# Performance work log

Hardware: AMD Instinct MI355X
Metric: run time of the kernel (lower is better)

Reference implementation:

```python
"""One inference step of a 2-layer hybrid decoder (gated DeltaNet / DSA sparse attention, interleaved),
serving a prompt group and a sample group with the same weights.

Trunk: 16 learned meta tokens are prepended to each prompt sequence. Layer i uses mixer (i mod 2):
  even layers: gated DeltaNet (combined in-projection -> short causal depthwise conv on q/k/v ->
               per-head decay gated delta rule, chunked with per-token causality -> gated RMSNorm -> out-proj)
  odd layers : DSA sparse attention (combined in-projection -> partial rotary -> lightning indexer
               I[t,s] = sum_h w[t,h] relu(q_idx[t,h].k_idx[s]) -> per-query top-k -> gathered GQA softmax)
Each mixer and each squared-ReLU MLP is wrapped in DeepNorm post-LN: x <- LN(alpha*x + f(x)).

Inputs:
  x_prompt (BATCH, SEQ, D_MODEL); x_sample (DEC_BATCH, DEC_SEQ, D_MODEL)
  state_gdn (N_GDN_LAYERS, DEC_BATCH, GDN_V_HEADS, GDN_HEAD_K, GDN_HEAD_V)   recurrent delta-rule matrix
  state_gdn_conv (N_GDN_LAYERS, DEC_BATCH, GDN_CONV_WIDTH-1, GDN_CONV_DIM) last pre-conv q/k/v rows
  cache_k, cache_v (N_DSA_LAYERS, N_POOL, PAGE_SIZE, ATT_KV_HEADS, ATT_HEAD_DIM) paged K/V (rotary applied)
  cache_idx_k (N_DSA_LAYERS, N_POOL, PAGE_SIZE, IDX_HEAD_DIM) paged indexer keys
  page_table (DEC_BATCH, PAST_LEN // PAGE_SIZE) int32 logical -> physical page
  then weights.
Output tuple:
  y_prompt (BATCH, SEQ, D_MODEL), y_sample (DEC_BATCH, DEC_SEQ, D_MODEL),
  gdn_state_prompt (N_GDN_LAYERS, BATCH, GDN_V_HEADS, GDN_HEAD_K, GDN_HEAD_V),
  gdn_conv_prompt (N_GDN_LAYERS, BATCH, GDN_CONV_WIDTH-1, GDN_CONV_DIM),
  gdn_state_sample (N_GDN_LAYERS, DEC_BATCH, GDN_V_HEADS, GDN_HEAD_K, GDN_HEAD_V),
  gdn_conv_sample (N_GDN_LAYERS, DEC_BATCH, GDN_CONV_WIDTH-1, GDN_CONV_DIM),
  k_prompt, v_prompt (N_DSA_LAYERS, BATCH, SEQ+N_META, ATT_KV_HEADS, ATT_HEAD_DIM),
  idx_k_prompt (N_DSA_LAYERS, BATCH, SEQ+N_META, IDX_HEAD_DIM),
  k_sample, v_sample (N_DSA_LAYERS, DEC_BATCH, DEC_SEQ, ATT_KV_HEADS, ATT_HEAD_DIM),
  idx_k_sample (N_DSA_LAYERS, DEC_BATCH, DEC_SEQ, IDX_HEAD_DIM)
"""
import math
import jax, jax.numpy as jnp
from jax import lax
import numpy as np

D_MODEL = 1024
BATCH = 4
SEQ = 4096
DEPTH = 2
DEC_BATCH = 128
DEC_SEQ = 4
PAST_LEN = 2048
PAGE_SIZE = 128

N_META = 16
D_FF = 4 * D_MODEL
LN_EPS = 1e-5
DEEPNORM_ALPHA = (2 * DEPTH) ** 0.25
DEEPNORM_BETA = (8 * DEPTH) ** -0.25
N_GDN_LAYERS = (DEPTH + 1) // 2
N_DSA_LAYERS = DEPTH // 2

GDN_K_HEADS = 8
GDN_V_HEADS = 16
GDN_HEAD_K = 128
GDN_HEAD_V = 128
GDN_KEY_DIM = GDN_K_HEADS * GDN_HEAD_K
GDN_VALUE_DIM = GDN_V_HEADS * GDN_HEAD_V
GDN_CONV_DIM = 2 * GDN_KEY_DIM + GDN_VALUE_DIM
GDN_CONV_WIDTH = 4
GDN_CHUNK = 64
GDN_IN_DIM = GDN_CONV_DIM + GDN_VALUE_DIM + 2 * GDN_V_HEADS
L2_EPS = 1e-6
RMS_EPS = 1e-6

ATT_HEADS = 8
ATT_KV_HEADS = 2
ATT_HEAD_DIM = 128
IDX_HEADS = 8
IDX_HEAD_DIM = 64
TOPK_MAX = 256
Q_BLOCK = 128
ROPE_THETA = 500000.0
ATT_ROT_DIM = ATT_HEAD_DIM // 4
IDX_ROT_DIM = IDX_HEAD_DIM // 4
DSA_SIZES = (ATT_HEADS * ATT_HEAD_DIM, ATT_KV_HEADS * ATT_HEAD_DIM, ATT_KV_HEADS * ATT_HEAD_DIM,
             IDX_HEADS * IDX_HEAD_DIM, IDX_HEAD_DIM, IDX_HEADS)
DSA_IN_DIM = sum(DSA_SIZES)


F32 = jnp.float32


def _layernorm(x, g, b):
    xf = x.astype(F32)
    mu = jnp.mean(xf, -1, keepdims=True)
    var = jnp.mean(jnp.square(xf - mu), -1, keepdims=True)
    return ((xf - mu) * lax.rsqrt(var + LN_EPS) * g.astype(F32) + b.astype(F32)).astype(x.dtype)


def _l2norm(x):
    xf = x.astype(F32)
    return xf * lax.rsqrt(jnp.sum(xf * xf, -1, keepdims=True) + L2_EPS)


def _rope_partial(x, pos, rot_dim):
    half = rot_dim // 2
    inv_freq = ROPE_THETA ** (-jnp.arange(half, dtype=F32) * 2.0 / rot_dim)
    ang = pos.astype(F32)[:, None] * inv_freq[None, :]
    cos = jnp.cos(ang)[:, None, :]
    sin = jnp.sin(ang)[:, None, :]
    xf = x.astype(F32)
    x1 = xf[..., :half]
    x2 = xf[..., half:rot_dim]
    out = jnp.concatenate([x1 * cos - x2 * sin, x2 * cos + x1 * sin, xf[..., rot_dim:]], -1)
    return out.astype(x.dtype)


def _sqrelu_mlp(x, w1, w2):
    return jnp.square(jax.nn.relu(x @ w1)) @ w2


def _gdn_project(x, w_in):
    proj = x @ w_in
    c0 = GDN_CONV_DIM
    c1 = c0 + GDN_VALUE_DIM
    mixed = proj[..., :c0]
    z = proj[..., c0:c1]
    b = proj[..., c1:c1 + GDN_V_HEADS]
    a = proj[..., c1 + GDN_V_HEADS:]
    return mixed, z, b, a


def _causal_conv_silu(xp, conv_w, T):
    out = xp[:, 0:T] * conv_w[0]
    for j in range(1, GDN_CONV_WIDTH):
        out = out + xp[:, j:j + T] * conv_w[j]
    return jax.nn.silu(out)


def _gdn_heads(mixed_c, b, a, a_log, dt_bias):
    B, T, _ = mixed_c.shape
    rep = GDN_V_HEADS // GDN_K_HEADS
    q = mixed_c[..., :GDN_KEY_DIM].reshape(B, T, GDN_K_HEADS, GDN_HEAD_K)
    k = mixed_c[..., GDN_KEY_DIM:2 * GDN_KEY_DIM].reshape(B, T, GDN_K_HEADS, GDN_HEAD_K)
    v = mixed_c[..., 2 * GDN_KEY_DIM:].reshape(B, T, GDN_V_HEADS, GDN_HEAD_V).astype(F32)
    q = jnp.repeat(_l2norm(q), rep, axis=2) * (GDN_HEAD_K ** -0.5)
    k = jnp.repeat(_l2norm(k), rep, axis=2)
    beta = jax.nn.sigmoid(b.astype(F32))
    g = -jnp.exp(a_log.astype(F32)) * jax.nn.softplus(a.astype(F32) + dt_bias.astype(F32))
    return q, k, v, beta, g


def _gdn_chunked(q, k, v, beta, g, s0):
    B, T, H, _ = q.shape
    dv = v.shape[-1]
    C = GDN_CHUNK
    N = T // C

    def to_chunks(t):
        return jnp.moveaxis(t.reshape((B, N, C) + t.shape[2:]), 3, 1)

    qc, kc, vc, bc = to_chunks(q), to_chunks(k), to_chunks(v), to_chunks(beta)
    gc = jnp.cumsum(to_chunks(g), axis=-1)
    tril = jnp.tril(jnp.ones((C, C), bool))
    strict = jnp.tril(jnp.ones((C, C), bool), -1)
    diff = gc[..., :, None] - gc[..., None, :]
    decay = jnp.where(tril, jnp.exp(jnp.where(tril, diff, 0.0)), 0.0)
    kk = jnp.einsum('bhncd,bhnsd->bhncs', kc, kc)
    a_mat = jnp.where(strict, kk * decay * bc[..., :, None], 0.0)
    eye = jnp.eye(C, dtype=F32)
    rhs = jnp.concatenate([vc * bc[..., None], kc * (bc * jnp.exp(gc))[..., None]], -1)
    sol = lax.linalg.triangular_solve(eye + a_mat, rhs, left_side=True, lower=True,
                                      unit_diagonal=True)
    u = sol[..., :dv]
    w = sol[..., dv:]
    qk = jnp.einsum('bhncd,bhnsd->bhncs', qc, kc) * decay
    qg = qc * jnp.exp(gc)[..., None]
    glast = gc[..., -1]
    kd = kc * jnp.exp(glast[..., None] - gc)[..., None]

    def step(S, xs):
        u_i, w_i, qg_i, qk_i, kd_i, gl_i = xs
        v_new = u_i - jnp.einsum('bhck,bhkv->bhcv', w_i, S)
        o = jnp.einsum('bhck,bhkv->bhcv', qg_i, S) + jnp.einsum('bhcs,bhsv->bhcv', qk_i, v_new)
        S = S * jnp.exp(gl_i)[..., None, None] + jnp.einsum('bhck,bhcv->bhkv', kd_i, v_new)
        return S, o

    xs = tuple(jnp.moveaxis(t, 2, 0) for t in (u, w, qg, qk, kd, glast))
    s_final, o = lax.scan(step, s0, xs)
    o = jnp.moveaxis(o, 0, 2).reshape(B, H, T, dv).transpose(0, 2, 1, 3)
    return o, s_final


def _gdn_output(o, z, norm_w, w_out, dtype):
    B, T = o.shape[:2]
    on = o * lax.rsqrt(jnp.mean(o * o, -1, keepdims=True) + RMS_EPS) * norm_w.astype(F32)
    zf = z.astype(F32).reshape(B, T, GDN_V_HEADS, GDN_HEAD_V)
    out = (on * jax.nn.silu(zf)).reshape(B, T, GDN_VALUE_DIM).astype(dtype)
    return out @ w_out


def _gdn_prompt(x, w_in, conv_w, a_log, dt_bias, norm_w, w_out):
    B, L, _ = x.shape
    mixed, z, b, a = _gdn_project(x, w_in)
    xp = jnp.concatenate([jnp.zeros((B, GDN_CONV_WIDTH - 1, GDN_CONV_DIM), mixed.dtype), mixed], 1)
    conv_tail = xp[:, -(GDN_CONV_WIDTH - 1):]
    q, k, v, beta, g = _gdn_heads(_causal_conv_silu(xp, conv_w, L), b, a, a_log, dt_bias)
    n_pad = (-N_META) % GDN_CHUNK
    n_tail = (-(n_pad + L)) % GDN_CHUNK

    def padt(t):
        return jnp.pad(t, ((0, 0), (n_pad, n_tail)) + ((0, 0),) * (t.ndim - 2))

    s0 = jnp.zeros((B, GDN_V_HEADS, GDN_HEAD_K, GDN_HEAD_V), F32)
    o, s_final = _gdn_chunked(padt(q), padt(k), padt(v), padt(beta), padt(g), s0)
    o = o[:, n_pad:n_pad + L]
    return _gdn_output(o, z, norm_w, w_out, x.dtype), s_final, conv_tail


def _gdn_sample(x, state, conv_state, w_in, conv_w, a_log, dt_bias, norm_w, w_out):
    B, T, _ = x.shape
    mixed, z, b, a = _gdn_project(x, w_in)
    xp = jnp.concatenate([conv_state.astype(mixed.dtype), mixed], 1)
    conv_new = xp[:, -(GDN_CONV_WIDTH - 1):]
    q, k, v, beta, g = _gdn_heads(_causal_conv_silu(xp, conv_w, T), b, a, a_log, dt_bias)

    def step(S, xs):
        q_t, k_t, v_t, b_t, g_t = xs
        S = S * jnp.exp(g_t)[..., None, None]
        delta = (v_t - jnp.einsum('bhk,bhkv->bhv', k_t, S)) * b_t[..., None]
        S = S + jnp.einsum('bhk,bhv->bhkv', k_t, delta)
        return S, jnp.einsum('bhk,bhkv->bhv', q_t, S)

    xs = tuple(jnp.moveaxis(t, 1, 0) for t in (q, k, v, beta, g))
    s_new, o = lax.scan(step, state.astype(F32), xs)
    o = jnp.moveaxis(o, 0, 1)
    return _gdn_output(o, z, norm_w, w_out, x.dtype), s_new, conv_new


def _dsa_project(x, pos, w_in, ik_g, ik_b):
    B, T, _ = x.shape
    splits = np.cumsum(DSA_SIZES)[:-1].tolist()
    q, k, v, iq, ik, iw = jnp.split(x @ w_in, splits, axis=-1)
    q = _rope_partial(q.reshape(B, T, ATT_HEADS, ATT_HEAD_DIM), pos, ATT_ROT_DIM)
    k = _rope_partial(k.reshape(B, T, ATT_KV_HEADS, ATT_HEAD_DIM), pos, ATT_ROT_DIM)
    v = v.reshape(B, T, ATT_KV_HEADS, ATT_HEAD_DIM)
    iq = _rope_partial(iq.reshape(B, T, IDX_HEADS, IDX_HEAD_DIM), pos, IDX_ROT_DIM)
    ik = _rope_partial(_layernorm(ik, ik_g, ik_b)[:, :, None, :], pos, IDX_ROT_DIM)[:, :, 0, :]
    iw = iw * (IDX_HEADS ** -0.5)
    return q, k, v, iq, ik, iw


def _index_topk(iq, iw, qpos, ik, topk):
    dots = jnp.einsum('bthd,bsd->bths', iq.astype(F32), ik.astype(F32))
    score = jnp.einsum('bth,bths->bts', iw.astype(F32), jax.nn.relu(dots)) * (IDX_HEAD_DIM ** -0.5)
    kpos = jnp.arange(ik.shape[1], dtype=jnp.int32)
    score = jnp.where(kpos[None, None, :] < N_META, jnp.inf, score)
    score = jnp.where(kpos[None, None, :] <= qpos[None, :, None], score, -jnp.inf)
    _, sel = lax.top_k(score, topk)
    valid = sel <= qpos[None, :, None]
    return sel, valid


def _sparse_attend(q, kg, vg, valid):
    B, T, H, Dh = q.shape
    G = H // ATT_KV_HEADS
    qg = q.reshape(B, T, ATT_KV_HEADS, G, Dh).astype(F32)
    s = jnp.einsum('bthgd,btkhd->bthgk', qg, kg.astype(F32)) * (Dh ** -0.5)
    s = jnp.where(valid[:, :, None, None, :], s, -jnp.inf)
    p = jax.nn.softmax(s, axis=-1)
    o = jnp.einsum('bthgk,btkhd->bthgd', p, vg.astype(F32))
    return o.reshape(B, T, H * Dh)


def _gather_rows(rows, sel):
    return jax.vmap(lambda r, s: r[s])(rows, sel)


def _dsa_prompt(x, w_in, ik_g, ik_b, w_o):
    B, L, _ = x.shape
    pos = jnp.arange(L, dtype=jnp.int32)
    q, k, v, iq, ik, iw = _dsa_project(x, pos, w_in, ik_g, ik_b)
    topk = min(TOPK_MAX, (L - N_META) // 4)
    n_blk = -(-L // Q_BLOCK)
    pad = n_blk * Q_BLOCK - L

    def padq(t):
        return jnp.pad(t, ((0, 0), (0, pad)) + ((0, 0),) * (t.ndim - 2))

    qp, iqp, iwp = padq(q), padq(iq), padq(iw)

    def block(i):
        s0 = i * Q_BLOCK
        qb = lax.dynamic_slice_in_dim(qp, s0, Q_BLOCK, axis=1)
        iqb = lax.dynamic_slice_in_dim(iqp, s0, Q_BLOCK, axis=1)
        iwb = lax.dynamic_slice_in_dim(iwp, s0, Q_BLOCK, axis=1)
        qpos = s0 + jnp.arange(Q_BLOCK, dtype=jnp.int32)
        sel, valid = _index_topk(iqb, iwb, qpos, ik, topk)
        return _sparse_attend(qb, _gather_rows(k, sel), _gather_rows(v, sel), valid)

    o = lax.map(block, jnp.arange(n_blk, dtype=jnp.int32))
    o = jnp.moveaxis(o, 0, 1).reshape(B, n_blk * Q_BLOCK, -1)[:, :L]
    return o.astype(x.dtype) @ w_o, k, v, ik


def _dsa_sample(x, cache_k, cache_v, cache_ik, page_table, w_in, ik_g, ik_b, w_o):
    B, T, _ = x.shape
    past = page_table.shape[1] * PAGE_SIZE
    pos = past + jnp.arange(T, dtype=jnp.int32)
    q, k, v, iq, ik, iw = _dsa_project(x, pos, w_in, ik_g, ik_b)
    ik_past = cache_ik[page_table].reshape(B, past, IDX_HEAD_DIM)
    ik_all = jnp.concatenate([ik_past.astype(ik.dtype), ik], 1)
    topk = min(TOPK_MAX, (past + T) // 4)
    sel, valid = _index_topk(iq, iw, pos, ik_all, topk)
    in_past = sel < past
    sp = jnp.minimum(sel, past - 1)
    phys = jax.vmap(lambda pt, s: pt[s])(page_table, sp // PAGE_SIZE)
    off = sp % PAGE_SIZE
    sn = jnp.clip(sel - past, 0, T - 1)

    def gather(pool, new):
        rows_past = pool[phys, off]
        rows_new = _gather_rows(new, sn)
        return jnp.where(in_past[..., None, None], rows_past.astype(new.dtype), rows_new)

    o = _sparse_attend(q, gather(cache_k, k), gather(cache_v, v), valid)
    return o.astype(x.dtype) @ w_o, k, v, ik


def setup_inputs(seed: int = 0) -> dict:
    key = jax.random.key(seed)
    ks = jax.random.split(key, 26)

    def nrm(kk, shape, scale=1.0):
        return jax.random.normal(kk, shape, F32) * scale

    n_pages = PAST_LEN // PAGE_SIZE
    n_used = DEC_BATCH * n_pages
    n_pool = n_used + (n_used + 3) // 4
    page_table = jax.random.permutation(ks[0], n_pool)[:n_used].reshape(DEC_BATCH, n_pages).astype(jnp.int32)
    ng, nd = N_GDN_LAYERS, N_DSA_LAYERS
    dt = jnp.exp(jax.random.uniform(ks[1], (ng, GDN_V_HEADS), F32, math.log(1e-3), math.log(1e-1)))
    return {
        "x_prompt": nrm(ks[2], (BATCH, SEQ, D_MODEL)),
        "x_sample": nrm(ks[3], (DEC_BATCH, DEC_SEQ, D_MODEL)),
        "state_gdn": nrm(ks[4], (ng, DEC_BATCH, GDN_V_HEADS, GDN_HEAD_K, GDN_HEAD_V), 0.2),
        "state_gdn_conv": nrm(ks[5], (ng, DEC_BATCH, GDN_CONV_WIDTH - 1, GDN_CONV_DIM)),
        "cache_k": nrm(ks[6], (nd, n_pool, PAGE_SIZE, ATT_KV_HEADS, ATT_HEAD_DIM)),
        "cache_v": nrm(ks[7], (nd, n_pool, PAGE_SIZE, ATT_KV_HEADS, ATT_HEAD_DIM)),
        "cache_idx_k": nrm(ks[8], (nd, n_pool, PAGE_SIZE, IDX_HEAD_DIM)),
        "page_table": page_table,
        "meta_tokens": nrm(ks[9], (N_META, D_MODEL)),
        "ln1_g": 1.0 + nrm(ks[10], (DEPTH, D_MODEL), 0.05),
        "ln1_b": nrm(ks[11], (DEPTH, D_MODEL), 0.02),
        "ln2_g": 1.0 + nrm(ks[12], (DEPTH, D_MODEL), 0.05),
        "ln2_b": nrm(ks[13], (DEPTH, D_MODEL), 0.02),
        "mlp_w1": nrm(ks[14], (DEPTH, D_MODEL, D_FF), D_MODEL ** -0.5),
        "mlp_w2": nrm(ks[15], (DEPTH, D_FF, D_MODEL), DEEPNORM_BETA * D_FF ** -0.5),
        "gdn_w_in": nrm(ks[16], (ng, D_MODEL, GDN_IN_DIM), D_MODEL ** -0.5),
        "gdn_conv_w": nrm(ks[17], (ng, GDN_CONV_WIDTH, GDN_CONV_DIM), GDN_CONV_WIDTH ** -0.5),
        "gdn_a_log": jnp.log(jax.random.uniform(ks[18], (ng, GDN_V_HEADS), F32, 1.0, 16.0)),
        "gdn_dt_bias": dt + jnp.log(-jnp.expm1(-dt)),
        "gdn_norm_w": 1.0 + nrm(ks[19], (ng, GDN_HEAD_V), 0.05),
        "gdn_w_out": nrm(ks[20], (ng, GDN_VALUE_DIM, D_MODEL), DEEPNORM_BETA * GDN_VALUE_DIM ** -0.5),
        "dsa_w_in": nrm(ks[21], (nd, D_MODEL, DSA_IN_DIM), D_MODEL ** -0.5),
        "dsa_ik_norm_g": 1.0 + nrm(ks[22], (nd, IDX_HEAD_DIM), 0.05),
        "dsa_ik_norm_b": nrm(ks[23], (nd, IDX_HEAD_DIM), 0.02),
        "dsa_w_o": nrm(ks[24], (nd, ATT_HEADS * ATT_HEAD_DIM, D_MODEL),
                       DEEPNORM_BETA * (ATT_HEADS * ATT_HEAD_DIM) ** -0.5),
    }


def reference(x_prompt, x_sample, state_gdn, state_gdn_conv, cache_k, cache_v, cache_idx_k, page_table,
              meta_tokens, ln1_g, ln1_b, ln2_g, ln2_b, mlp_w1, mlp_w2,
              gdn_w_in, gdn_conv_w, gdn_a_log, gdn_dt_bias, gdn_norm_w, gdn_w_out,
              dsa_w_in, dsa_ik_norm_g, dsa_ik_norm_b, dsa_w_o):
    B = x_prompt.shape[0]
    meta = jnp.broadcast_to(meta_tokens[None].astype(x_prompt.dtype), (B, N_META, D_MODEL))
    hp = jnp.concatenate([meta, x_prompt], 1)
    hs = x_sample
    gsp, gcp, gss, gcs = [], [], [], []
    kp, vp, ikp, ksm, vsm, iks = [], [], [], [], [], []
    for i in range(DEPTH):
        j = i // 2
        if i % 2 == 0:
            mp, s_p, c_p = _gdn_prompt(hp, gdn_w_in[j], gdn_conv_w[j], gdn_a_log[j], gdn_dt_bias[j],
                                       gdn_norm_w[j], gdn_w_out[j])
            ms, s_s, c_s = _gdn_sample(hs, state_gdn[j], state_gdn_conv[j], gdn_w_in[j], gdn_conv_w[j],
                                       gdn_a_log[j], gdn_dt_bias[j], gdn_norm_w[j], gdn_w_out[j])
            gsp.append(s_p.astype(state_gdn.dtype))
            gcp.append(c_p.astype(state_gdn_conv.dtype))
            gss.append(s_s.astype(state_gdn.dtype))
            gcs.append(c_s.astype(state_gdn_conv.dtype))
        else:
            mp, k_p, v_p, ik_p = _dsa_prompt(hp, dsa_w_in[j], dsa_ik_norm_g[j], dsa_ik_norm_b[j], dsa_w_o[j])
            ms, k_s, v_s, ik_s = _dsa_sample(hs, cache_k[j], cache_v[j], cache_idx_k[j], page_table,
                                             dsa_w_in[j], dsa_ik_norm_g[j], dsa_ik_norm_b[j], dsa_w_o[j])
            kp.append(k_p)
            vp.append(v_p)
            ikp.append(ik_p)
            ksm.append(k_s)
            vsm.append(v_s)
            iks.append(ik_s)
        hp = _layernorm(DEEPNORM_ALPHA * hp + mp, ln1_g[i], ln1_b[i])
        hs = _layernorm(DEEPNORM_ALPHA * hs + ms, ln1_g[i], ln1_b[i])
        hp = _layernorm(DEEPNORM_ALPHA * hp + _sqrelu_mlp(hp, mlp_w1[i], mlp_w2[i]), ln2_g[i], ln2_b[i])
        hs = _layernorm(DEEPNORM_ALPHA * hs + _sqrelu_mlp(hs, mlp_w1[i], mlp_w2[i]), ln2_g[i], ln2_b[i])
    y_prompt = hp[:, N_META:]
    return (y_prompt, hs, jnp.stack(gsp), jnp.stack(gcp), jnp.stack(gss), jnp.stack(gcs),
            jnp.stack(kp), jnp.stack(vp), jnp.stack(ikp), jnp.stack(ksm), jnp.stack(vsm), jnp.stack(iks))
```

## Files before the change

### kernel.hip

```cpp
#include <hip/hip_runtime.h>
#include <stdint.h>
#include <stdio.h>

#ifndef MEGA
#define MEGA 1
#endif

namespace {

typedef unsigned short bf16_t;
typedef short bf16x8 __attribute__((ext_vector_type(8)));
typedef float f32x4 __attribute__((ext_vector_type(4)));

constexpr int D = 1024, BATCH = 4, SEQ = 4096, NMETA = 16, LP = SEQ + NMETA;
constexpr int DB = 128, DS = 4, PAST = 2048;
constexpr int NPR = BATCH * LP;
constexpr int NSR = DB * DS;
constexpr int NT = NPR + NSR;
constexpr int MPAD = 17152;
constexpr int DFF = 4096;
constexpr int GIN = 6176, GIN_PAD = 6400;
constexpr int DIN = 2120, DIN_PAD = 2304;
constexpr int NTHR = 512;
constexpr int LPAD = 4160;
constexpr int LDS_BYTES = 150 * 1024;
constexpr float ALPHA = 1.4142135623730951f;

struct Params {
    const float *x_prompt, *x_sample, *state_gdn, *state_conv, *cache_k, *cache_v, *cache_ik;
    const int* page_table;
    const float *meta, *ln1_g, *ln1_b, *ln2_g, *ln2_b, *mlp_w1, *mlp_w2, *gdn_w_in, *gdn_conv_w, *gdn_a_log, *gdn_dt_bias,
        *gdn_norm_w, *gdn_w_out, *dsa_w_in, *dsa_ik_g, *dsa_ik_b, *dsa_w_o;
    float *y_prompt, *y_sample, *gs_prompt, *gc_prompt, *gs_sample, *gc_sample, *k_prompt, *v_prompt, *ik_prompt, *k_sample,
        *v_sample, *ik_sample;
    unsigned* bar;
    bf16_t *wt_gin, *wt_gout, *wt_w1, *wt_w2, *wt_din, *wt_do;
    bf16_t *hA, *hB;
    float* preln;
    bf16_t *mixed, *z;
    float* ba;
    bf16_t *gated, *act;
    float *p1, *qr, *iq, *iw;
    int* sel;
    bf16_t *g_negw, *g_qg, *g_kdT, *g_aqk;
    float *g_u, *g_dec;
    bf16_t* g_o;
    float* rope_tab;
    float* slab;
    bf16_t *q_b, *k_b, *vt_b, *iq_b, *ik_b;
    unsigned long long* maskT;
};

__device__ const double kInvFreq[16] = {1.0, 0.44036660267178046, 0.19392274474868576, 0.08539710028576561,
    0.03760603093086393, 0.016560440080994446, 0.007292664737217109, 0.003211445994752591, 0.001414213562373095,
    0.000622772421914596, 0.0002742481756762073, 0.00012076973741146504, 5.318295896944988e-05, 2.341999896140934e-05,
    1.031338537721246e-05, 4.5416704806078695e-06};

__device__ __forceinline__ float bf2f(bf16_t h) { return __uint_as_float(((unsigned)h) << 16); }
typedef __bf16 hwbf16x2 __attribute__((ext_vector_type(2)));
typedef float f32x2 __attribute__((ext_vector_type(2)));
typedef float f32x16 __attribute__((ext_vector_type(16)));
typedef unsigned u32x4 __attribute__((ext_vector_type(4)));
__device__ __forceinline__ unsigned pk2(float lo, float hi) {
    const f32x2 v = {lo, hi};
    return __builtin_bit_cast(unsigned, __builtin_convertvector(v, hwbf16x2));
}
__device__ __forceinline__ bf16_t f2bf(float f) { return (bf16_t)(pk2(f, 0.f) & 0xffffu); }
__device__ __forceinline__ void st_bf16x4(bf16_t* p, f32x4 v) {
    uint2 o; o.x = pk2(v[0], v[1]); o.y = pk2(v[2], v[3]);
    *(uint2*)p = o;
}
__device__ __forceinline__ f32x4 cvt_bf16x4(uint2 o) {
    f32x4 v; v[0] = __uint_as_float(o.x << 16); v[1] = __uint_as_float(o.x & 0xffff0000u);
    v[2] = __uint_as_float(o.y << 16); v[3] = __uint_as_float(o.y & 0xffff0000u);
    return v;
}
__device__ __forceinline__ f32x4 ld_bf16x4(const bf16_t* p) {
    uint2 o = *(const uint2*)p;
    f32x4 v; v[0] = __uint_as_float(o.x << 16); v[1] = __uint_as_float(o.x & 0xffff0000u);
    v[2] = __uint_as_float(o.y << 16); v[3] = __uint_as_float(o.y & 0xffff0000u);
    return v;
}
__device__ __forceinline__ float wave_sum(float v) {
#pragma unroll
    for (int o = 1; o < 64; o <<= 1) v += __shfl_xor(v, o);
    return v;
}
__device__ __forceinline__ float wave_max(float v) {
#pragma unroll
    for (int o = 1; o < 64; o <<= 1) v = fmaxf(v, __shfl_xor(v, o));
    return v;
}
__device__ __forceinline__ int wave_sum_i(int v) {
#pragma unroll
    for (int o = 1; o < 64; o <<= 1) v += __shfl_xor(v, o);
    return v;
}
__device__ __forceinline__ float silu(float x) { return x * __builtin_amdgcn_rcpf(1.f + __expf(-x)); }
__device__ __forceinline__ int tid_opaque() { int t = threadIdx.x; asm volatile("" : "+v"(t)); return t; }
__device__ __forceinline__ void lds_barrier() { asm volatile("s_waitcnt lgkmcnt(0)\n\ts_barrier" ::: "memory"); }
__device__ __forceinline__ void lds_fence() { asm volatile("s_waitcnt lgkmcnt(0)" ::: "memory"); }

__device__ __forceinline__ void transpose_convert(const float* __restrict__ W, int K, int N, int Npad, bf16_t* __restrict__ WT, float* tile,
                                  int bid, int nb) {
    const int tid = tid_opaque();
    const int tk = K / 64, tn = Npad / 64;
    for (int it = bid; it < tk * tn; it += nb) {
        const int kb = it / tn, nbk = it % tn, k0 = kb * 64, n0 = nbk * 64;
#pragma unroll
        for (int i = 0; i < 8; ++i) {
            const int r = (tid >> 6) + 8 * i, c = tid & 63, n = n0 + c;
            tile[r * 65 + c] = (n < N) ? W[(size_t)(k0 + r) * N + n] : 0.f;
        }
        __syncthreads();
        {
            const int rn = tid >> 3, c8 = (tid & 7) * 8;
            const float* tp = tile + c8 * 65 + rn;
            uint4 o;
            o.x = pk2(tp[0], tp[65]); o.y = pk2(tp[2 * 65], tp[3 * 65]); o.z = pk2(tp[4 * 65], tp[5 * 65]); o.w = pk2(tp[6 * 65], tp[7 * 65]);
            *(uint4*)(WT + (size_t)(n0 + rn) * K + k0 + c8) = o;
        }
        __syncthreads();
    }
}

__device__ __forceinline__ void phase_prologue(const Params& p, char* smem, int bid, int nb) {
    float* tile = (float*)smem;
    transpose_convert(p.gdn_w_in, D, GIN, GIN_PAD, p.wt_gin, tile, bid, nb);
    for (int idx = bid * NTHR + tid_opaque(); idx < LP * 24; idx += nb * NTHR) {
        const int pos = idx / 24, f = idx % 24;
        const int fi = (f < 16) ? f : (f - 16) * 2;
        const double rev = (double)pos * kInvFreq[fi] * 0.15915494309189535;
        const float r = (float)(rev - floor(rev));
        p.rope_tab[idx * 2] = __builtin_amdgcn_cosf(r);
        p.rope_tab[idx * 2 + 1] = __builtin_amdgcn_sinf(r);
    }
    for (int idx = bid * NTHR + tid_opaque(); idx < MPAD * 256; idx += nb * NTHR) {
        const int row = idx >> 8, c4 = (idx & 255) * 4;
        f32x4 v = {0.f, 0.f, 0.f, 0.f};
        if (row < NPR) {
            const int b = row / LP, t = row % LP;
            const float* src = (t < NMETA) ? (p.meta + (size_t)t * D) : (p.x_prompt + ((size_t)b * SEQ + (t - NMETA)) * D);
            v = *(const f32x4*)(src + c4);
        } else if (row < NT) {
            v = *(const f32x4*)(p.x_sample + (size_t)(row - NPR) * D + c4);
        }
        st_bf16x4(p.hA + (size_t)row * D + c4, v);
    }
}

template <class Epi>
__device__ __forceinline__ void gemm_phase(const bf16_t* __restrict__ A, int lda, const bf16_t* __restrict__ Bt, int K, int Mtiles, int Ntiles,
                           const Epi& epi, char* smem, int bid, int nb) {
    bf16_t* As = (bf16_t*)smem;
    bf16_t* Bs = As + 256 * 72;
    const int tid = tid_opaque(), lane = tid & 63, wave = tid >> 6;
    const int wm = wave >> 1, wn = wave & 1;
    const int fr = lane & 15, fq = lane >> 4;
    const int ntiles = Mtiles * Ntiles;
    const int nk = K / 64;
    for (int tile = bid; tile < ntiles; tile += nb) {
        const int tm = tile % Mtiles, tn = tile / Mtiles;
        const bf16_t* Ag = A + (size_t)tm * 256 * lda;
        const bf16_t* Bg = Bt + (size_t)tn * 128 * K;
        f32x4 acc[4][4];
#pragma unroll
        for (int i = 0; i < 4; ++i)
#pragma unroll
            for (int j = 0; j < 4; ++j) acc[i][j] = (f32x4){0.f, 0.f, 0.f, 0.f};
        const int c0 = tid, c1 = tid + 512, c2 = tid + 1024, c3 = tid + 1536;
        const bf16_t* ga0 = Ag + (size_t)(c0 >> 3) * lda + (c0 & 7) * 8;
        const bf16_t* ga1 = Ag + (size_t)(c1 >> 3) * lda + (c1 & 7) * 8;
        const bf16_t* ga2 = Ag + (size_t)(c2 >> 3) * lda + (c2 & 7) * 8;
        const bf16_t* ga3 = Ag + (size_t)(c3 >> 3) * lda + (c3 & 7) * 8;
        const bf16_t* gb0 = Bg + (size_t)(c0 >> 3) * K + (c0 & 7) * 8;
        const bf16_t* gb1 = Bg + (size_t)(c1 >> 3) * K + (c1 & 7) * 8;
        bf16_t* sa0 = As + (c0 >> 3) * 72 + (c0 & 7) * 8;
        bf16_t* sa1 = As + (c1 >> 3) * 72 + (c1 & 7) * 8;
        bf16_t* sa2 = As + (c2 >> 3) * 72 + (c2 & 7) * 8;
        bf16_t* sa3 = As + (c3 >> 3) * 72 + (c3 & 7) * 8;
        bf16_t* sb0 = Bs + (c0 >> 3) * 72 + (c0 & 7) * 8;
        bf16_t* sb1 = Bs + (c1 >> 3) * 72 + (c1 & 7) * 8;
        uint4 ra0 = *(const uint4*)ga0, ra1 = *(const uint4*)ga1, ra2 = *(const uint4*)ga2, ra3 = *(const uint4*)ga3;
        uint4 rb0 = *(const uint4*)gb0, rb1 = *(const uint4*)gb1;
        *(uint4*)sa0 = ra0; *(uint4*)sa1 = ra1; *(uint4*)sa2 = ra2; *(uint4*)sa3 = ra3; *(uint4*)sb0 = rb0; *(uint4*)sb1 = rb1;
        __syncthreads();
        for (int kt = 0; kt < nk; ++kt) {
            const bool more = (kt + 1 < nk);
            if (more) {
                const int k0 = (kt + 1) * 64;
                ra0 = *(const uint4*)(ga0 + k0); ra1 = *(const uint4*)(ga1 + k0); ra2 = *(const uint4*)(ga2 + k0); ra3 = *(const uint4*)(ga3 + k0);
                rb0 = *(const uint4*)(gb0 + k0); rb1 = *(const uint4*)(gb1 + k0);
            }
#pragma unroll
            for (int kk = 0; kk < 2; ++kk) {
                bf16x8 af[4], bfr[4];
#pragma unroll
                for (int i = 0; i < 4; ++i) af[i] = *(const bf16x8*)(As + (wm * 64 + i * 16 + fr) * 72 + kk * 32 + fq * 8);
#pragma unroll
                for (int j = 0; j < 4; ++j) bfr[j] = *(const bf16x8*)(Bs + (wn * 64 + j * 16 + fr) * 72 + kk * 32 + fq * 8);
#pragma unroll
                for (int i = 0; i < 4; ++i)
#pragma unroll
                    for (int j = 0; j < 4; ++j) acc[i][j] = __builtin_amdgcn_mfma_f32_16x16x32_bf16(bfr[j], af[i], acc[i][j], 0, 0, 0);
            }
            __syncthreads();
            if (more) {
                *(uint4*)sa0 = ra0; *(uint4*)sa1 = ra1; *(uint4*)sa2 = ra2; *(uint4*)sa3 = ra3; *(uint4*)sb0 = rb0; *(uint4*)sb1 = rb1;
                __syncthreads();
            }
        }
#pragma unroll
        for (int i = 0; i < 4; ++i)
#pragma unroll
            for (int j = 0; j < 4; ++j) {
                const int row = tm * 256 + wm * 64 + i * 16 + fr, col = tn * 128 + wn * 64 + j * 16 + fq * 4;
                epi(row, col, acc[i][j]);
            }
    }
}

namespace pg8 {
#define PG8_LAS __attribute__((address_space(3)))
constexpr int BM = 256, BK = 64, HALF = 128, HTB = HALF * BK * 2  , STAGE_BYTES = 8 * HTB, NXCD = 8, WGM = 8;
__device__ __forceinline__ int lds_byte(int r, int c) { const int st = (r >> 4) * 2 + (c >> 5), rr = r & 15, cc = c & 31, ob = rr * 64 + cc * 2; return st * 1024 + (ob ^ (((ob >> 9) & 1) << 5)); }
__device__ __forceinline__ void stage_rc(int b, int& R, int& C) { const int st = b / 1024, sb = b % 1024, swz = sb ^ (((sb >> 9) & 1) << 5); R = (st >> 1) * 16 + swz / 64; C = (st & 1) * 32 + (swz % 64) / 2; }
struct Unit { int pm, pn, pk; };
struct Gemm { const bf16_t* A; const bf16_t* Bt; int K; int splits; };
struct StaticOrder {
    int nM, nN, nNr, pm0, nwg, G, c;
    __device__ void init(int nM_, int nNr_, int splits, int pm0_, int G_, int c_) { nM = nM_; nNr = nNr_; nN = nNr_ * splits; pm0 = pm0_; nwg = nM * nN; G = G_; c = c_; }
    __device__ bool next(int i, Unit& u) const {
        const long L = (long)i * G + c; if (L >= nwg) return false;
        int wgid = (int)L; { const int q = nwg / NXCD, r = nwg % NXCD, xcd = wgid % NXCD, off = wgid / NXCD; wgid = (xcd < r ? xcd * (q + 1) : r * (q + 1) + (xcd - r) * q) + off; }
        const int nig = WGM * nN, gid = wgid / nig, fm = gid * WGM, gsz = (nM - fm) < WGM ? (nM - fm) : WGM;
        const int pnv = (wgid % nig) / gsz;
        u.pm = pm0 + fm + ((wgid % nig) % gsz); u.pn = pnv % nNr; u.pk = pnv / nNr; return true;
    }
};
template <class Epi>
__device__ __forceinline__ void gemm_phase(PG8_LAS unsigned char* lds, const Gemm g, const StaticOrder& S, const Epi& E) {
    const int tid = tid_opaque(), wid = __builtin_amdgcn_readfirstlane(tid >> 6), lane = tid & 63, wr = wid >> 2, wc = wid & 3, fr = lane & 15, fq = lane >> 4;
    const int K = g.K, Kp = K / g.splits, nt = Kp / BK;
    unsigned voffA[2], voffB[2];
#pragma unroll
    for (int i = 0; i < 2; ++i) { int R, C; stage_rc(tid * 16 + i * 8192, R, C); voffA[i] = (unsigned)(R * K + C) * 2u; voffB[i] = voffA[i]; }
    const size_t kstep = (size_t)(BK * 2);
    const size_t hstep = (size_t)HALF * K * 2;
    const size_t tstep = 2 * hstep;
    const size_t pstep = (size_t)Kp * 2;
    const unsigned ldsw = (unsigned)wid * 1024u;
    const int aoff = lds_byte(wr * 64 + fr, fq * 8), boff = lds_byte(wc * 32 + fr, fq * 8);
#define PG8_SA(b, h) (((b) * 2 + (h)) * HTB)
#define PG8_SB(b, h) ((4 + (b) * 2 + (h)) * HTB)
#define PG8_STAGE(bufoff, gbase, voff) do { _Pragma("unroll") for (int _i = 0; _i < 2; ++_i) \
        __builtin_amdgcn_global_load_lds((const unsigned*)((const char*)(gbase) + (voff)[_i]), (PG8_LAS unsigned*)(lds + (bufoff) + ldsw + _i * 8192), 16, 0, 0); } while (0)
#define PG8_LDA(dst, b, h) do { _Pragma("unroll") for (int m = 0; m < 4; ++m) _Pragma("unroll") for (int k = 0; k < 2; ++k) dst[m][k] = *(const PG8_LAS bf16x8*)(lds + PG8_SA(b, h) + aoff + m * 2048 + k * 1024); } while (0)
#define PG8_LDB(dst, b, h) do { _Pragma("unroll") for (int n = 0; n < 2; ++n) _Pragma("unroll") for (int k = 0; k < 2; ++k) dst[n][k] = *(const PG8_LAS bf16x8*)(lds + PG8_SB(b, h) + boff + n * 2048 + k * 1024); } while (0)
#define PG8_MMA(ai, bj, At, Bt) do { __builtin_amdgcn_s_setprio(1); _Pragma("unroll") for (int m = 0; m < 4; ++m) _Pragma("unroll") for (int n = 0; n < 2; ++n) _Pragma("unroll") for (int k = 0; k < 2; ++k) \
        acc[ai][bj][m][n] = __builtin_amdgcn_mfma_f32_16x16x32_bf16(Bt[n][k], At[m][k], acc[ai][bj][m][n], 0, 0, 0); __builtin_amdgcn_s_setprio(0); } while (0)
#define PG8_WAIT_V(n) asm volatile("s_waitcnt vmcnt(" #n ")" ::: "memory")
#define PG8_WAIT_L(n) asm volatile("s_waitcnt lgkmcnt(" #n ")" ::: "memory")
#define PG8_BAR __builtin_amdgcn_s_barrier()
#define PG8_SCHED __builtin_amdgcn_sched_barrier(0)
    Unit cur, nxt; int ui = 0;
    if (!S.next(0, cur)) return;
    f32x4 acc[2][2][4][2];
#pragma unroll
    for (int a = 0; a < 2; ++a)
#pragma unroll
        for (int b = 0; b < 2; ++b)
#pragma unroll
            for (int m = 0; m < 4; ++m)
#pragma unroll
                for (int n = 0; n < 2; ++n) acc[a][b][m][n] = (f32x4){0.f, 0.f, 0.f, 0.f};
    bf16x8 At[4][2], B0[2][2], B1[2][2];
    const char* cA = (const char*)g.A + (size_t)cur.pm * tstep + (size_t)cur.pk * pstep; const char* cB = (const char*)g.Bt + (size_t)cur.pn * tstep + (size_t)cur.pk * pstep;
    PG8_STAGE(PG8_SB(0, 0), cB, voffB); PG8_STAGE(PG8_SA(0, 0), cA, voffA); PG8_STAGE(PG8_SB(0, 1), cB + hstep, voffB); PG8_STAGE(PG8_SA(0, 1), cA + hstep, voffA);
    if (wr == 1) PG8_BAR;
    PG8_WAIT_V(4); PG8_BAR;
    PG8_STAGE(PG8_SB(1, 0), cB + kstep, voffB); PG8_STAGE(PG8_SA(1, 0), cA + kstep, voffA); PG8_STAGE(PG8_SB(1, 1), cB + hstep + kstep, voffB);
    PG8_WAIT_V(6); PG8_BAR;
    for (;;) {
        const bool has_next = S.next(ui + 1, nxt);
        const char* nA = has_next ? (const char*)g.A + (size_t)nxt.pm * tstep + (size_t)nxt.pk * pstep : cA; const char* nB = has_next ? (const char*)g.Bt + (size_t)nxt.pn * tstep + (size_t)nxt.pk * pstep : cB;
        for (int t = 0; t < nt; t += 2) {
            const bool last = (t == nt - 2);
            const char* a1 = cA + (size_t)(t + 1) * kstep;
            const char* a2 = last ? nA : cA + (size_t)(t + 2) * kstep; const char* b2 = last ? nB : cB + (size_t)(t + 2) * kstep;
            const char* a3 = a2 + kstep; const char* b3 = b2 + kstep;
            PG8_LDB(B0, 0, 0); PG8_SCHED; PG8_LDA(At, 0, 0); PG8_STAGE(PG8_SA(1, 1), a1 + hstep, voffA);
            PG8_WAIT_L(8); PG8_BAR; PG8_WAIT_L(0); PG8_MMA(0, 0, At, B0); PG8_BAR; PG8_SCHED;
            PG8_LDB(B1, 0, 1); PG8_STAGE(PG8_SB(0, 0), b2, voffB);
            PG8_BAR; PG8_WAIT_L(0); PG8_MMA(0, 1, At, B1); PG8_BAR;
            PG8_LDA(At, 0, 1); PG8_STAGE(PG8_SA(0, 0), a2, voffA);
            PG8_BAR; PG8_WAIT_L(0); PG8_MMA(1, 0, At, B0); PG8_BAR; PG8_SCHED;
            PG8_STAGE(PG8_SB(0, 1), b2 + hstep, voffB);
            PG8_WAIT_V(6); PG8_BAR; PG8_MMA(1, 1, At, B1); PG8_BAR;
            PG8_LDB(B0, 1, 0); PG8_SCHED; PG8_LDA(At, 1, 0); PG8_STAGE(PG8_SA(0, 1), a2 + hstep, voffA);
            PG8_WAIT_L(8); PG8_BAR; PG8_WAIT_L(0); PG8_MMA(0, 0, At, B0); PG8_BAR; PG8_SCHED;
            PG8_LDB(B1, 1, 1); PG8_STAGE(PG8_SB(1, 0), b3, voffB);
            PG8_BAR; PG8_WAIT_L(0); PG8_MMA(0, 1, At, B1); PG8_BAR;
            PG8_LDA(At, 1, 1); PG8_STAGE(PG8_SA(1, 0), a3, voffA);
            PG8_BAR; PG8_WAIT_L(0); PG8_MMA(1, 0, At, B0); PG8_BAR; PG8_SCHED;
            PG8_STAGE(PG8_SB(1, 1), b3 + hstep, voffB);
            PG8_WAIT_V(6); PG8_BAR; PG8_MMA(1, 1, At, B1); PG8_BAR;
        }
#pragma unroll
        for (int ai = 0; ai < 2; ++ai)
#pragma unroll
            for (int m = 0; m < 4; ++m)
#pragma unroll
                for (int bj = 0; bj < 2; ++bj)
#pragma unroll
                    for (int n = 0; n < 2; ++n)
                        E(cur.pm * BM + ai * HALF + wr * 64 + m * 16 + fr, cur.pn * BM + bj * HALF + wc * 32 + n * 16 + 4 * fq, acc[ai][bj][m][n], cur.pk);
        if (!has_next) break;
#pragma unroll
        for (int a = 0; a < 2; ++a)
#pragma unroll
            for (int b = 0; b < 2; ++b)
#pragma unroll
                for (int m = 0; m < 4; ++m)
#pragma unroll
                    for (int n = 0; n < 2; ++n) acc[a][b][m][n] = (f32x4){0.f, 0.f, 0.f, 0.f};
        cur = nxt; cA = nA; cB = nB; ++ui;
    }
    PG8_WAIT_V(0);
    if (wr == 0) PG8_BAR;
    PG8_BAR;
#undef PG8_SA
#undef PG8_SB
#undef PG8_STAGE
#undef PG8_LDA
#undef PG8_LDB
#undef PG8_MMA
#undef PG8_WAIT_V
#undef PG8_WAIT_L
#undef PG8_BAR
#undef PG8_SCHED
}
}

template <class Epi>
__device__ __forceinline__ void gemm_big(const bf16_t* A, int K, const bf16_t* Bt, int Npad, const Epi& e, char* smem, int bid, int nb) {
    pg8::StaticOrder S; S.init(MPAD / 256, Npad / 256, 1, 0, nb, bid);
    pg8::gemm_phase((PG8_LAS unsigned char*)smem, pg8::Gemm{A, Bt, K, 1}, S, e);
}
template <class Epi1, class Epi2>
__device__ __forceinline__ void gemm_n1024(const bf16_t* A, int K, const bf16_t* Bt, const Epi1& e1, const Epi2& e2, int splits, char* smem, int bid, int nb) {
    pg8::StaticOrder S; S.init(64, 4, 1, 0, nb, bid);
    pg8::gemm_phase((PG8_LAS unsigned char*)smem, pg8::Gemm{A, Bt, K, 1}, S, e1);
    pg8::StaticOrder S2; S2.init(3, 4, splits, 64, nb, bid);
    pg8::gemm_phase((PG8_LAS unsigned char*)smem, pg8::Gemm{A, Bt, K, splits}, S2, e2);
}

struct EpiGdnIn {
    bf16_t *mixed, *z; float* ba;
    __device__ __forceinline__ void operator()(int row, int col, f32x4 v, int = 0) const {
        if (col < 4096) st_bf16x4(mixed + (size_t)row * 4096 + col, v);
        else if (col < 6144) st_bf16x4(z + (size_t)row * 2048 + (col - 4096), v);
        else if (col < 6176) *(f32x4*)(ba + (size_t)row * 32 + (col - 6144)) = v;
    }
};
struct EpiResid {
    float* out; const bf16_t* h;
    __device__ __forceinline__ void operator()(int row, int col, f32x4 v, int = 0) const {
        const f32x4 r = ld_bf16x4(h + (size_t)row * D + col);
        *(f32x4*)(out + (size_t)row * D + col) = v + r * ALPHA;
    }
};
struct EpiSlab {
    float* slab;
    __device__ __forceinline__ void operator()(int row, int col, f32x4 v, int pk) const {
        *(f32x4*)(slab + ((size_t)pk * 768 + (row - 16384)) * D + col) = v;
    }
};
struct EpiRelu2 {
    bf16_t* act;
    __device__ __forceinline__ void operator()(int row, int col, f32x4 v, int = 0) const {
#pragma unroll
        for (int e = 0; e < 4; ++e) { const float r = fmaxf(v[e], 0.f); v[e] = r * r; }
        st_bf16x4(act + (size_t)row * DFF + col, v);
    }
};
struct EpiF32 {
    float* out; int ld;
    __device__ __forceinline__ void operator()(int row, int col, f32x4 v, int = 0) const { *(f32x4*)(out + (size_t)row * ld + col) = v; }
};

__device__ __forceinline__ void ln_phase(const float* X, const float* __restrict__ g, const float* __restrict__ bta, bf16_t* Hout,
                         float* yp, float* ys, const float* slab, int splits, const bf16_t* hres, int bid, int nb) {
    const int tid_ = tid_opaque(); const int lane = tid_ & 63, wave = tid_ >> 6;
    f32x4 gv[4], bv[4];
#pragma unroll
    for (int j = 0; j < 4; ++j) { gv[j] = *(const f32x4*)(g + j * 256 + lane * 4); bv[j] = *(const f32x4*)(bta + j * 256 + lane * 4); }
    for (int row = bid * 8 + wave; row < NT; row += nb * 8) {
        f32x4 v[4]; float s = 0.f;
        if (row < 16384) {
#pragma unroll
            for (int j = 0; j < 4; ++j) v[j] = *(const f32x4*)(X + (size_t)row * D + j * 256 + lane * 4);
        } else {
#pragma unroll
            for (int j = 0; j < 4; ++j) v[j] = ld_bf16x4(hres + (size_t)row * D + j * 256 + lane * 4) * ALPHA;
            for (int pk = 0; pk < splits; ++pk) {
                const float* sp = slab + ((size_t)pk * 768 + (row - 16384)) * D + lane * 4;
#pragma unroll
                for (int j = 0; j < 4; ++j) v[j] += *(const f32x4*)(sp + j * 256);
            }
        }
#pragma unroll
        for (int j = 0; j < 4; ++j) s += (v[j][0] + v[j][1]) + (v[j][2] + v[j][3]);
        const float mean = wave_sum(s) * (1.f / D);
        float s2 = 0.f;
#pragma unroll
        for (int j = 0; j < 4; ++j) { v[j] = v[j] - mean; s2 += (v[j][0] * v[j][0] + v[j][1] * v[j][1]) + (v[j][2] * v[j][2] + v[j][3] * v[j][3]); }
        const float rstd = rsqrtf(wave_sum(s2) * (1.f / D) + 1e-5f);
        float* yo = nullptr;
        if (yp) {
            if (row < NPR) { const int b = row / LP, t = row % LP; if (t >= NMETA) yo = yp + ((size_t)b * SEQ + (t - NMETA)) * D; }
            else yo = ys + (size_t)(row - NPR) * D;
        }
#pragma unroll
        for (int j = 0; j < 4; ++j) {
            const f32x4 o = v[j] * rstd * gv[j] + bv[j];
            if (Hout) st_bf16x4(Hout + (size_t)row * D + j * 256 + lane * 4, o);
            if (yo) *(f32x4*)(yo + j * 256 + lane * 4) = o;
        }
    }
}

__device__ __forceinline__ void gdn_sample_pass(const Params& p, char* smem, int pass, int tid) {
    float* sq = (float*)smem;
    float* sk = sq + 256;
    float* part = sk + 256;
    float* part2 = part + 16;
    const int lane = tid & 63, wave = tid >> 6, ug = wave >> 2, wq = wave & 3;
    const int half = lane >> 5, v = wq * 32 + (lane & 31);
    const int u = pass * 2 + ug, b = u >> 4, h = u & 15, kh = h >> 1;
    const size_t row0 = (size_t)NPR + (size_t)b * DS;
    float S[64];
    {
        const float* Sp = p.state_gdn + ((size_t)(b * 16 + h) * 128 + half * 64) * 128 + v;
#pragma unroll
        for (int k = 0; k < 64; ++k) S[k] = Sp[(size_t)k * 128];
    }
    const float Aexp = __expf(p.gdn_a_log[h]);
    const float dtb = p.gdn_dt_bias[h];
    const float nw = p.gdn_norm_w[v];
    const int chA = (half ? 1024 : 0) + kh * 128 + v, chv = 2048 + h * 128 + v;
    float cA[4], cv[4];
#pragma unroll
    for (int j = 0; j < 4; ++j) { cA[j] = p.gdn_conv_w[j * 4096 + chA]; cv[j] = p.gdn_conv_w[j * 4096 + chv]; }
    float xA[7], xv[7];
#pragma unroll
    for (int i = 0; i < 3; ++i) {
        const float* cs = p.state_conv + ((size_t)b * 3 + i) * 4096;
        xA[i] = cs[chA]; xv[i] = cs[chv];
    }
#pragma unroll
    for (int i = 0; i < 4; ++i) {
        const bf16_t* mr = p.mixed + (row0 + i) * 4096;
        xA[3 + i] = bf2f(mr[chA]); xv[3 + i] = bf2f(mr[chv]);
    }
    float* sqg = sq + ug * 128;
    float* skg = sk + ug * 128;
    float* pg = part + ug * 8;
    float* pg2 = part2 + ug * 4;
    const float* kmine = skg + half * 64;
    const float* qmine = sqg + half * 64;
#pragma unroll
    for (int t = 0; t < DS; ++t) {
        const float yA = silu(xA[t] * cA[0] + xA[t + 1] * cA[1] + xA[t + 2] * cA[2] + xA[t + 3] * cA[3]);
        const float yv = silu(xv[t] * cv[0] + xv[t + 1] * cv[1] + xv[t + 2] * cv[2] + xv[t + 3] * cv[3]);
        (half ? skg : sqg)[v] = yA;
        float ssA = yA * yA;
#pragma unroll
        for (int o = 1; o < 32; o <<= 1) ssA += __shfl_xor(ssA, o);
        if ((lane & 31) == 0) pg[wq * 2 + half] = ssA;
        lds_barrier();
        const float qn = rsqrtf((pg[0] + pg[2]) + (pg[4] + pg[6]) + 1e-6f) * 0.08838834764831845f;
        const float kn = rsqrtf((pg[1] + pg[3]) + (pg[5] + pg[7]) + 1e-6f);
        const float* bap = p.ba + (row0 + t) * 32;
        const float beta = 1.f / (1.f + __expf(-bap[h]));
        const float aa = bap[16 + h] + dtb;
        const float sp = (aa > 20.f) ? aa : log1pf(__expf(aa));
        const float dec = __expf(-Aexp * sp);
        float kS0 = 0.f, kS1 = 0.f;
#pragma unroll
        for (int k = 0; k < 64; k += 4) {
            const f32x4 kk = *(const f32x4*)(kmine + k);
            S[k] *= dec; S[k + 1] *= dec; S[k + 2] *= dec; S[k + 3] *= dec;
            kS0 += kk[0] * S[k]; kS1 += kk[1] * S[k + 1]; kS0 += kk[2] * S[k + 2]; kS1 += kk[3] * S[k + 3];
        }
        float kS = kS0 + kS1;
        kS += __shfl_xor(kS, 32);
        const float delta = (yv - kS * kn) * beta * kn;
        float o0 = 0.f, o1 = 0.f;
#pragma unroll
        for (int k = 0; k < 64; k += 4) {
            const f32x4 kk = *(const f32x4*)(kmine + k);
            const f32x4 qq = *(const f32x4*)(qmine + k);
            S[k] += kk[0] * delta; S[k + 1] += kk[1] * delta; S[k + 2] += kk[2] * delta; S[k + 3] += kk[3] * delta;
            o0 += qq[0] * S[k]; o1 += qq[1] * S[k + 1]; o0 += qq[2] * S[k + 2]; o1 += qq[3] * S[k + 3];
        }
        float o = o0 + o1;
        o = (o + __shfl_xor(o, 32)) * qn;
        float s3 = o * o;
#pragma unroll
        for (int x = 1; x < 32; x <<= 1) s3 += __shfl_xor(s3, x);
        if (lane == 0) pg2[wq] = s3;
        lds_barrier();
        if (half == 0) {
            const float rms = rsqrtf(((pg2[0] + pg2[1]) + (pg2[2] + pg2[3])) * (1.f / 128.f) + 1e-6f);
            const float zz = bf2f(p.z[(row0 + t) * 2048 + h * 128 + v]);
            p.gated[(row0 + t) * 2048 + h * 128 + v] = f2bf(o * rms * nw * silu(zz));
        }
    }
    {
        float* So = p.gs_sample + ((size_t)(b * 16 + h) * 128 + half * 64) * 128 + v;
#pragma unroll
        for (int k = 0; k < 64; ++k) So[(size_t)k * 128] = S[k];
    }
    lds_barrier();
}

#define MFMA32(a, b, c) __builtin_amdgcn_mfma_f32_32x32x16_bf16((a), (b), (c), 0, 0, 0)
constexpr int NCH = 65;
constexpr int NCU = BATCH * 16 * NCH;
__device__ __forceinline__ int crow(int reg, int hh) { return (reg & 3) + 8 * (reg >> 2) + 4 * hh; }
__device__ __forceinline__ bf16x8 pack_step(const f32x16& x, int s) {
    u32x4 q;
    q[0] = pk2(x[8 * s + 0], x[8 * s + 1]); q[1] = pk2(x[8 * s + 2], x[8 * s + 3]);
    q[2] = pk2(x[8 * s + 4], x[8 * s + 5]); q[3] = pk2(x[8 * s + 6], x[8 * s + 7]);
    return __builtin_bit_cast(bf16x8, q);
}
__device__ __forceinline__ bf16x8 frag_perm(const bf16_t* p0) {
    const uint2 lo = *(const uint2*)p0, hi = *(const uint2*)(p0 + 8);
    u32x4 q; q[0] = lo.x; q[1] = lo.y; q[2] = hi.x; q[3] = hi.y;
    return __builtin_bit_cast(bf16x8, q);
}

constexpr int SA_KB = 64 * 136 * 2, SA_VB = 2 * SA_KB, SA_AM = 3 * SA_KB, SA_SM = SA_AM + 64 * 68 * 4, SA_GROUP_BYTES = SA_SM + 5 * 64 * 4;
__device__ __forceinline__ void gdn_stageA(const Params& p, char* smem0, int bid, int nb) {
    {
        const int tid = tid_opaque();
        for (int idx = bid * NTHR + tid; idx < (BATCH + DB) * 3 * 4096; idx += nb * NTHR) {
            const int c = idx & 4095, r = (idx >> 12) % 3, b = idx / (3 * 4096);
            if (b < BATCH) p.gc_prompt[idx] = bf2f(p.mixed[((size_t)b * LP + (LP - 3) + r) * 4096 + c]);
            else { const int bs = b - BATCH; p.gc_sample[(size_t)(bs * 3 + r) * 4096 + c] = bf2f(p.mixed[((size_t)NPR + bs * 4 + 1 + r) * 4096 + c]); }
        }
    }
    for (int base = bid * 2; base < NCU; base += nb * 2) {
        const int tid = tid_opaque(), lane = tid & 63, grp = tid >> 8, wg = (tid >> 6) & 3, t2 = tid & 255;
        unsigned zofs = 0; asm volatile("" : "+v"(zofs));
        char* smem = smem0 + zofs + grp * SA_GROUP_BYTES;
        bf16_t* Qb = (bf16_t*)smem;
        bf16_t* Kb = (bf16_t*)(smem + SA_KB);
        bf16_t* Vb = (bf16_t*)(smem + SA_VB);
        float* Am = (float*)(smem + SA_AM);
        float* sbeta = (float*)(smem + SA_SM);
        float* sgc = sbeta + 64;
        float* segc = sgc + 64;
        float* sekd = segc + 64;
        float* srk = sekd + 64;
        const int u = base + grp;
        const int h = u & 15, n = (u >> 4) % NCH, b = u / (16 * NCH);
        const int kh = h >> 1;
        const size_t su = (size_t)((b * 16 + h) * NCH + n);
        const int t0 = n * 64;
        {
            const int cq = lane & 31, tsel = lane >> 5;
            const int tl0 = 16 * wg + 8 * tsel;
#pragma unroll
            for (int part = 0; part < 3; ++part) {
                const int chb = ((part == 0) ? (kh * 128) : (part == 1) ? (1024 + kh * 128) : (2048 + h * 128)) + cq * 4;
                f32x4 cw[4];
#pragma unroll
                for (int j = 0; j < 4; ++j) cw[j] = *(const f32x4*)(p.gdn_conv_w + j * 4096 + chb);
                uint2 xr[11];
#pragma unroll
                for (int i = 0; i < 11; ++i) {
                    const int t = t0 + tl0 - 3 + i;
                    if (t >= 0 && t < LP) xr[i] = *(const uint2*)(p.mixed + ((size_t)b * LP + t) * 4096 + chb);
                    else xr[i] = make_uint2(0u, 0u);
                }
                f32x4 yv[8];
                float ssv[8];
#pragma unroll
                for (int i = 0; i < 8; ++i) {
                    const f32x4 a = cvt_bf16x4(xr[i]) * cw[0] + cvt_bf16x4(xr[i + 1]) * cw[1] + cvt_bf16x4(xr[i + 2]) * cw[2] + cvt_bf16x4(xr[i + 3]) * cw[3];
                    const bool valid = (t0 + tl0 + i) < LP;
#pragma unroll
                    for (int e2 = 0; e2 < 4; ++e2) yv[i][e2] = valid ? silu(a[e2]) : 0.f;
                    ssv[i] = (yv[i][0] * yv[i][0] + yv[i][1] * yv[i][1]) + (yv[i][2] * yv[i][2] + yv[i][3] * yv[i][3]);
                }
                if (part < 2) {
#pragma unroll
                    for (int o = 1; o < 32; o <<= 1)
#pragma unroll
                        for (int i = 0; i < 8; ++i) ssv[i] += __shfl_xor(ssv[i], o);
                }
                bf16_t* dst = (part == 0) ? Qb : (part == 1) ? Kb : Vb;
#pragma unroll
                for (int i = 0; i < 8; ++i) {
                    f32x4 y = yv[i];
                    if (part < 2) y = y * (rsqrtf(ssv[i] + 1e-6f) * ((part == 0) ? 0.08838834764831845f : 1.f));
                    st_bf16x4(dst + (tl0 + i) * 136 + cq * 4, y);
                }
            }
        }
        if (wg == 0) {
            const int c = lane, t = t0 + c;
            float beta = 0.f, g = 0.f;
            if (t < LP) {
                const float* bap = p.ba + ((size_t)b * LP + t) * 32;
                beta = 1.f / (1.f + __expf(-bap[h]));
                const float aa = bap[16 + h] + p.gdn_dt_bias[h];
                const float sp = (aa > 20.f) ? aa : log1pf(__expf(aa));
                g = -__expf(p.gdn_a_log[h]) * sp;
            }
            float gc = g;
#pragma unroll
            for (int o = 1; o < 64; o <<= 1) { const float v = __shfl_up(gc, o); if (lane >= o) gc += v; }
            const float glast = __shfl(gc, 63);
            sbeta[c] = beta; sgc[c] = gc; segc[c] = __expf(gc); sekd[c] = __expf(glast - gc); srk[c] = beta * __expf(gc);
            if (lane == 0) p.g_dec[su] = __expf(glast);
        }
        lds_barrier();
        {
            const int ti = wg >> 1, tj = wg & 1;
            const int r = lane & 31, hh = lane >> 5;
            const int c = 32 * tj + r;
            const float gcc = sgc[c], bc = sbeta[c];
#pragma unroll
            for (int which = 0; which < 2; ++which) {
                f32x16 acc;
#pragma unroll
                for (int i = 0; i < 16; ++i) acc[i] = 0.f;
                const bf16_t* Ap = Kb + (32 * ti + r) * 136 + 8 * hh;
                const bf16_t* Bp = (which ? Qb : Kb) + (32 * tj + r) * 136 + 8 * hh;
#pragma unroll
                for (int ks = 0; ks < 8; ++ks) acc = MFMA32(*(const bf16x8*)(Ap + 16 * ks), *(const bf16x8*)(Bp + 16 * ks), acc);
                if (which == 0) {
#pragma unroll
                    for (int reg = 0; reg < 16; ++reg) {
                        const int cp = 32 * ti + crow(reg, hh);
                        const float dcy = __expf(fminf(gcc - sgc[cp], 0.f));
                        Am[c * 68 + cp] = (cp < c) ? (bc * acc[reg] * dcy) : 0.f;
                    }
                } else {
                    bf16_t* aq = p.g_aqk + su * 4096 + (size_t)c * 64;
#pragma unroll
                    for (int g4 = 0; g4 < 4; ++g4) {
                        const int cp0 = 32 * ti + 8 * g4 + 4 * hh;
                        f32x4 v;
#pragma unroll
                        for (int e2 = 0; e2 < 4; ++e2) {
                            const int cp = cp0 + e2;
                            const float dcy = __expf(fminf(gcc - sgc[cp], 0.f));
                            v[e2] = (cp <= c) ? (acc[4 * g4 + e2] * dcy) : 0.f;
                        }
                        st_bf16x4(aq + cp0, v);
                    }
                }
            }
        }
        {
#pragma unroll
            for (int it = 0; it < 4; ++it) {
                const int chk = t2 + 256 * it, c = chk >> 4, d0 = (chk & 15) * 8;
                const float ee = segc[c];
                const uint4 raw = *(const uint4*)(Qb + c * 136 + d0);
                uint4 o;
                o.x = pk2(__uint_as_float(raw.x << 16) * ee, __uint_as_float(raw.x & 0xffff0000u) * ee);
                o.y = pk2(__uint_as_float(raw.y << 16) * ee, __uint_as_float(raw.y & 0xffff0000u) * ee);
                o.z = pk2(__uint_as_float(raw.z << 16) * ee, __uint_as_float(raw.z & 0xffff0000u) * ee);
                o.w = pk2(__uint_as_float(raw.w << 16) * ee, __uint_as_float(raw.w & 0xffff0000u) * ee);
                *(uint4*)(p.g_qg + su * 8192 + c * 128 + d0) = o;
            }
#pragma unroll
            for (int it = 0; it < 4; ++it) {
                const int item = t2 + 256 * it, d = item & 127, c0 = (item >> 7) * 8;
                float v[8];
#pragma unroll
                for (int i = 0; i < 8; ++i) v[i] = bf2f(Kb[(c0 + i) * 136 + d]) * sekd[c0 + i];
                uint4 o; o.x = pk2(v[0], v[1]); o.y = pk2(v[2], v[3]); o.z = pk2(v[4], v[5]); o.w = pk2(v[6], v[7]);
                *(uint4*)(p.g_kdT + su * 8192 + d * 64 + c0) = o;
            }
        }
        lds_barrier();
        {
            const int col = 64 * wg + lane;
            const float* rs = sbeta + __builtin_amdgcn_readfirstlane((wg < 2) ? 0 : 256);
            const bf16_t* src = ((wg < 2) ? Vb : Kb) + (col & 127);
            float x[64];
#pragma unroll
            for (int i = 0; i < 64; ++i) x[i] = bf2f(src[i * 136]) * rs[i];
#pragma unroll
            for (int i0 = 0; i0 < 64; i0 += 4) {
                float a0 = x[i0], a1 = x[i0 + 1], a2 = x[i0 + 2], a3 = x[i0 + 3];
#pragma unroll
                for (int j4 = 0; j4 < i0; j4 += 4) {
                    const f32x4 r0 = *(const f32x4*)(Am + (i0) * 68 + j4), r1 = *(const f32x4*)(Am + (i0 + 1) * 68 + j4);
                    const f32x4 r2 = *(const f32x4*)(Am + (i0 + 2) * 68 + j4), r3 = *(const f32x4*)(Am + (i0 + 3) * 68 + j4);
                    a0 -= r0[0] * x[j4]; a1 -= r1[0] * x[j4]; a2 -= r2[0] * x[j4]; a3 -= r3[0] * x[j4];
                    a0 -= r0[1] * x[j4 + 1]; a1 -= r1[1] * x[j4 + 1]; a2 -= r2[1] * x[j4 + 1]; a3 -= r3[1] * x[j4 + 1];
                    a0 -= r0[2] * x[j4 + 2]; a1 -= r1[2] * x[j4 + 2]; a2 -= r2[2] * x[j4 + 2]; a3 -= r3[2] * x[j4 + 2];
                    a0 -= r0[3] * x[j4 + 3]; a1 -= r1[3] * x[j4 + 3]; a2 -= r2[3] * x[j4 + 3]; a3 -= r3[3] * x[j4 + 3];
                    if ((j4 & 12) == 12) asm volatile("" ::: "memory");
                }
                const f32x4 t1 = *(const f32x4*)(Am + (i0 + 1) * 68 + i0), t2v = *(const f32x4*)(Am + (i0 + 2) * 68 + i0), t3 = *(const f32x4*)(Am + (i0 + 3) * 68 + i0);
                a1 -= t1[0] * a0;
                a2 -= t2v[0] * a0; a2 -= t2v[1] * a1;
                a3 -= t3[0] * a0; a3 -= t3[1] * a1; a3 -= t3[2] * a2;
                x[i0] = a0; x[i0 + 1] = a1; x[i0 + 2] = a2; x[i0 + 3] = a3;
                asm volatile("" ::: "memory");
            }
            if (wg < 2) {
                float* up = p.g_u + su * 8192 + col;
#pragma unroll
                for (int i = 0; i < 64; ++i) up[i * 128] = x[i];
            } else {
                bf16_t* wp = p.g_negw + su * 8192 + (col - 128);
#pragma unroll
                for (int i = 0; i < 64; ++i) wp[i * 128] = f2bf(-x[i]);
            }
        }
        lds_barrier();
    }
}

constexpr int GB_NW = 0, GB_QG = 64 * 136, GB_KD = 2 * 64 * 136, GB_AQ = 2 * 64 * 136 + 128 * 72, GB_ELEMS = 2 * 64 * 136 + 128 * 72 + 64 * 72;
__device__ __forceinline__ void gdn_chain(const Params& p, char* smem, int b, int h) {
    bf16_t* lds = (bf16_t*)smem;
    const int tid = tid_opaque(), lane = tid & 63, wave = tid >> 6;
    const int r = lane & 31, hh = lane >> 5;
    const size_t su0 = (size_t)(b * 16 + h) * NCH;
    const bool loader = wave >= 4;
    const int t2 = tid - 256;
    uint4 sa0, sa1, sa2, sa3, sa4, sa5, sa6, sa7, sa8, sa9, sa10, sa11, sa12, sa13;
    uint4 sb0, sb1, sb2, sb3, sb4, sb5, sb6, sb7, sb8, sb9, sb10, sb11, sb12, sb13;
    f32x16 S[4], un0, un1;
#pragma unroll
    for (int i = 0; i < 4; ++i)
#pragma unroll
        for (int j = 0; j < 16; ++j) S[i][j] = 0.f;
    const int ch0 = t2, ch1 = t2 + 256, ch2 = t2 + 512, ch3 = t2 + 768;
#define GB_GLOAD(P, n_) do { const size_t su_ = su0 + (n_); \
        const bf16_t* a_ = p.g_negw + su_ * 8192; const bf16_t* b_ = p.g_qg + su_ * 8192; const bf16_t* c_ = p.g_kdT + su_ * 8192; const bf16_t* d_ = p.g_aqk + su_ * 4096; \
        P##0 = *(const uint4*)(a_ + (size_t)ch0 * 8); P##1 = *(const uint4*)(a_ + (size_t)ch1 * 8); P##2 = *(const uint4*)(a_ + (size_t)ch2 * 8); P##3 = *(const uint4*)(a_ + (size_t)ch3 * 8); \
        P##4 = *(const uint4*)(b_ + (size_t)ch0 * 8); P##5 = *(const uint4*)(b_ + (size_t)ch1 * 8); P##6 = *(const uint4*)(b_ + (size_t)ch2 * 8); P##7 = *(const uint4*)(b_ + (size_t)ch3 * 8); \
        P##8 = *(const uint4*)(c_ + (size_t)ch0 * 8); P##9 = *(const uint4*)(c_ + (size_t)ch1 * 8); P##10 = *(const uint4*)(c_ + (size_t)ch2 * 8); P##11 = *(const uint4*)(c_ + (size_t)ch3 * 8); \
        P##12 = *(const uint4*)(d_ + (size_t)ch0 * 8); P##13 = *(const uint4*)(d_ + (size_t)ch1 * 8); } while (0)
#define GB_SSTORE(P, buf_) do { bf16_t* q_ = (buf_); \
        *(uint4*)(q_ + GB_NW + (ch0 >> 4) * 136 + (ch0 & 15) * 8) = P##0; *(uint4*)(q_ + GB_NW + (ch1 >> 4) * 136 + (ch1 & 15) * 8) = P##1; \
        *(uint4*)(q_ + GB_NW + (ch2 >> 4) * 136 + (ch2 & 15) * 8) = P##2; *(uint4*)(q_ + GB_NW + (ch3 >> 4) * 136 + (ch3 & 15) * 8) = P##3; \
        *(uint4*)(q_ + GB_QG + (ch0 >> 4) * 136 + (ch0 & 15) * 8) = P##4; *(uint4*)(q_ + GB_QG + (ch1 >> 4) * 136 + (ch1 & 15) * 8) = P##5; \
        *(uint4*)(q_ + GB_QG + (ch2 >> 4) * 136 + (ch2 & 15) * 8) = P##6; *(uint4*)(q_ + GB_QG + (ch3 >> 4) * 136 + (ch3 & 15) * 8) = P##7; \
        *(uint4*)(q_ + GB_KD + (ch0 >> 3) * 72 + (ch0 & 7) * 8) = P##8; *(uint4*)(q_ + GB_KD + (ch1 >> 3) * 72 + (ch1 & 7) * 8) = P##9; \
        *(uint4*)(q_ + GB_KD + (ch2 >> 3) * 72 + (ch2 & 7) * 8) = P##10; *(uint4*)(q_ + GB_KD + (ch3 >> 3) * 72 + (ch3 & 7) * 8) = P##11; \
        *(uint4*)(q_ + GB_AQ + (ch0 >> 3) * 72 + (ch0 & 7) * 8) = P##12; *(uint4*)(q_ + GB_AQ + (ch1 >> 3) * 72 + (ch1 & 7) * 8) = P##13; } while (0)
#define GB_ULOAD(n_) do { const float* up_ = p.g_u + (su0 + (n_)) * 8192 + 32 * wave + r; \
        _Pragma("unroll") for (int reg_ = 0; reg_ < 16; ++reg_) { un0[reg_] = up_[(crow(reg_, hh)) * 128]; un1[reg_] = up_[(32 + crow(reg_, hh)) * 128]; } } while (0)
    if (loader) {
        bf16_t* buf0 = lds;
        bf16_t* buf1 = lds + GB_ELEMS;
        GB_GLOAD(sa, 0); GB_SSTORE(sa, buf0);
        GB_GLOAD(sa, 1);
        lds_barrier();
        for (int n = 0; n < NCH; n += 2) {
            if (n + 2 < NCH) { GB_GLOAD(sb, n + 2); }
            if (n + 1 < NCH) { GB_SSTORE(sa, buf1); }
            lds_barrier();
            if (n + 1 >= NCH) break;
            if (n + 3 < NCH) { GB_GLOAD(sa, n + 3); }
            if (n + 2 < NCH) { GB_SSTORE(sb, buf0); }
            lds_barrier();
        }
    } else {
        GB_ULOAD(0);
        float dec_next = p.g_dec[su0];
        lds_barrier();
        for (int n = 0; n < NCH; ++n) {
            unsigned zofs = 0; asm volatile("" : "+v"(zofs));
            bf16_t* cur = lds + (n & 1) * GB_ELEMS + zofs;
            const bool more = (n + 1 < NCH);
            const float dec = dec_next;
            if (more) dec_next = p.g_dec[su0 + n + 1];
            f32x16 vn[2], o[2];
            vn[0] = un0; vn[1] = un1;
#pragma unroll
            for (int j = 0; j < 16; ++j) { o[0][j] = 0.f; o[1][j] = 0.f; }
            if (more) { GB_ULOAD(n + 1); }
#pragma unroll
            for (int kt = 0; kt < 4; ++kt)
#pragma unroll
                for (int s = 0; s < 2; ++s) {
                    const bf16x8 sb = pack_step(S[kt], s);
                    const int k0 = 32 * kt + 16 * s + 4 * hh;
#pragma unroll
                    for (int ct = 0; ct < 2; ++ct) {
                        vn[ct] = MFMA32(frag_perm(cur + GB_NW + (32 * ct + r) * 136 + k0), sb, vn[ct]);
                        o[ct] = MFMA32(frag_perm(cur + GB_QG + (32 * ct + r) * 136 + k0), sb, o[ct]);
                    }
                }
            bf16x8 vb[2][2];
#pragma unroll
            for (int ct = 0; ct < 2; ++ct)
#pragma unroll
                for (int s = 0; s < 2; ++s) vb[ct][s] = pack_step(vn[ct], s);
#pragma unroll
            for (int s = 0; s < 2; ++s) {
                o[0] = MFMA32(frag_perm(cur + GB_AQ + (r) * 72 + 16 * s + 4 * hh), vb[0][s], o[0]);
                o[1] = MFMA32(frag_perm(cur + GB_AQ + (32 + r) * 72 + 16 * s + 4 * hh), vb[0][s], o[1]);
                o[1] = MFMA32(frag_perm(cur + GB_AQ + (32 + r) * 72 + 32 + 16 * s + 4 * hh), vb[1][s], o[1]);
            }
#pragma unroll
            for (int dt = 0; dt < 4; ++dt) {
                S[dt] = S[dt] * dec;
#pragma unroll
                for (int ckt = 0; ckt < 2; ++ckt)
#pragma unroll
                    for (int s = 0; s < 2; ++s)
                        S[dt] = MFMA32(frag_perm(cur + GB_KD + (32 * dt + r) * 72 + 32 * ckt + 16 * s + 4 * hh), vb[ckt][s], S[dt]);
            }
            asm volatile("" :: "v"(un0), "v"(un1), "v"(dec_next));
#pragma unroll
            for (int ct = 0; ct < 2; ++ct)
#pragma unroll
                for (int reg = 0; reg < 16; ++reg) {
                    const int t = 64 * n + 32 * ct + crow(reg, hh);
                    if (t < LP) p.g_o[(((size_t)b * LP + t) * 16 + h) * 128 + 32 * wave + r] = f2bf(o[ct][reg]);
                }
            lds_barrier();
        }
    }
    if (!loader) {
#pragma unroll
        for (int dt = 0; dt < 4; ++dt)
#pragma unroll
            for (int reg = 0; reg < 16; ++reg)
                p.gs_prompt[((size_t)(b * 16 + h) * 128 + 32 * dt + crow(reg, hh)) * 128 + 32 * wave + r] = S[dt][reg];
    }
    lds_barrier();
}

__device__ __forceinline__ void gdn_seq_phase(const Params& p, char* smem, int bid, int nb, int rep = 0) {
    if (bid < 64) gdn_chain(p, smem, bid >> 4, bid & 15);
    else {
        float* tile = (float*)smem;
        const int b2 = bid - 64, n2 = nb - 64;
        transpose_convert(p.gdn_w_out, 2048, D, D, p.wt_gout, tile, b2, n2);
        transpose_convert(p.mlp_w1, D, DFF, DFF, p.wt_w1, tile, b2, n2);
        transpose_convert(p.mlp_w1 + (size_t)D * DFF, D, DFF, DFF, p.wt_w1 + (size_t)D * DFF, tile, b2, n2);
        transpose_convert(p.mlp_w2, DFF, D, D, p.wt_w2, tile, b2, n2);
        transpose_convert(p.mlp_w2 + (size_t)D * DFF, DFF, D, D, p.wt_w2 + (size_t)D * DFF, tile, b2, n2);
        transpose_convert(p.dsa_w_in, D, DIN, DIN_PAD, p.wt_din, tile, b2, n2);
        transpose_convert(p.dsa_w_o, D, D, D, p.wt_do, tile, b2, n2);
    }
    int* slot = (int*)(smem + LDS_BYTES - 32);
    const int tid = tid_opaque();
    for (;;) {
        if (threadIdx.x == 0) *slot = (int)atomicAdd(p.bar + 3520 + 16 * rep, 1u);
        lds_barrier();
        const int u = *slot;
        lds_barrier();
        if (u >= DB * 16 / 2) break;
        gdn_sample_pass(p, smem, u, tid_opaque());
    }
}

__device__ __forceinline__ void gdn_gate_phase(const Params& p, int bid, int nb) {
    const int tid_ = tid_opaque(); const int lane = tid_ & 63, wave = tid_ >> 6;
    const int sub = lane >> 4, l16 = lane & 15;
    f32x4 nw0 = *(const f32x4*)(p.gdn_norm_w + l16 * 8), nw1 = *(const f32x4*)(p.gdn_norm_w + l16 * 8 + 4);
    for (int it4 = bid * 8 + wave; it4 < NPR * 4; it4 += nb * 8) {
        const size_t off = ((size_t)it4 * 4 + sub) * 128 + l16 * 8;
        const uint4 ov = *(const uint4*)(p.g_o + off);
        const uint4 zv = *(const uint4*)(p.z + off);
        const f32x4 o0 = cvt_bf16x4(make_uint2(ov.x, ov.y)), o1 = cvt_bf16x4(make_uint2(ov.z, ov.w));
        const f32x4 z0 = cvt_bf16x4(make_uint2(zv.x, zv.y)), z1 = cvt_bf16x4(make_uint2(zv.z, zv.w));
        float ss = ((o0[0] * o0[0] + o0[1] * o0[1]) + (o0[2] * o0[2] + o0[3] * o0[3])) + ((o1[0] * o1[0] + o1[1] * o1[1]) + (o1[2] * o1[2] + o1[3] * o1[3]));
#pragma unroll
        for (int x = 1; x < 16; x <<= 1) ss += __shfl_xor(ss, x);
        const float rms = rsqrtf(ss * (1.f / 128.f) + 1e-6f);
        uint4 g;
        g.x = pk2(o0[0] * rms * nw0[0] * silu(z0[0]), o0[1] * rms * nw0[1] * silu(z0[1]));
        g.y = pk2(o0[2] * rms * nw0[2] * silu(z0[2]), o0[3] * rms * nw0[3] * silu(z0[3]));
        g.z = pk2(o1[0] * rms * nw1[0] * silu(z1[0]), o1[1] * rms * nw1[1] * silu(z1[1]));
        g.w = pk2(o1[2] * rms * nw1[2] * silu(z1[2]), o1[3] * rms * nw1[3] * silu(z1[3]));
        *(uint4*)(p.gated + off) = g;
    }
}

__device__ __forceinline__ void rope4(const float* tab, int fi, f32x4 x, f32x4 partner, bool first, f32x4& o) {
    const f32x4 t0 = *(const f32x4*)(tab + fi * 2), t1 = *(const f32x4*)(tab + fi * 2 + 4);
    const float sg = first ? -1.f : 1.f;
    o[0] = x[0] * t0[0] + sg * partner[0] * t0[1];
    o[1] = x[1] * t0[2] + sg * partner[1] * t0[3];
    o[2] = x[2] * t1[0] + sg * partner[2] * t1[1];
    o[3] = x[3] * t1[2] + sg * partner[3] * t1[3];
}
__device__ __forceinline__ void dsa_post_phase(const Params& p, char* smem, int bid, int nb) {
    bf16_t* vt = (bf16_t*)smem;
    for (int u = bid; u < BATCH * 65 + 8; u += nb) {
        const int tid = tid_opaque(); const int lane = tid & 63, wave = tid >> 6;
        const bool prompt = u < BATCH * 65;
        const int b = prompt ? (u / 65) : 0, t0 = prompt ? (u % 65) * 64 : 0;
        for (int r8 = 0; r8 < 8; ++r8) {
            const int tl = wave * 8 + r8;
            const int t = t0 + tl;
            const bool rvalid = prompt ? (t < LP) : true;
            const int row = prompt ? (b * LP + t) : (NPR + (u - BATCH * 65) * 64 + tl);
            if (!rvalid) {
                for (int e = lane; e < 256; e += 64) vt[e * 72 + tl] = 0;
                continue;
            }
            const float* P = p.p1 + (size_t)row * DIN_PAD;
            const int pos = prompt ? t : (PAST + ((row - NPR) & 3));
            const float* tab = p.rope_tab + (size_t)pos * 48;
            float* kout = prompt ? (p.k_prompt + (size_t)row * 256) : (p.k_sample + (size_t)(row - NPR) * 256);
            float* vout = prompt ? (p.v_prompt + (size_t)row * 256) : (p.v_sample + (size_t)(row - NPR) * 256);
#pragma unroll
            for (int j = 0; j < 5; ++j) {
                const int e0 = (lane + 64 * j) * 4, d0 = e0 & 127;
                f32x4 x = *(const f32x4*)(P + e0);
                if (d0 < 32) {
                    const bool first = d0 < 16;
                    const f32x4 pr = *(const f32x4*)(P + (first ? e0 + 16 : e0 - 16));
                    rope4(tab, d0 & 15, x, pr, first, x);
                }
                if (j < 4) {
                    if (prompt) st_bf16x4(p.q_b + (size_t)row * 1024 + e0, x * 0.12751743f);
                    else *(f32x4*)(p.qr + (size_t)row * 1024 + e0) = x;
                } else {
                    const int ek = e0 - 1024;
                    *(f32x4*)(kout + ek) = x;
                    if (prompt) st_bf16x4(p.k_b + ((size_t)(b * 2 + (ek >> 7)) * LPAD + t) * 128 + d0, x);
                }
            }
            {
                const int e0 = lane * 4;
                const f32x4 x = *(const f32x4*)(P + 1280 + e0);
                *(f32x4*)(vout + e0) = x;
                if (prompt) {
#pragma unroll
                    for (int i = 0; i < 4; ++i) vt[(e0 + i) * 72 + tl] = f2bf(x[i]);
                }
            }
#pragma unroll
            for (int j = 0; j < 2; ++j) {
                const int e0 = (lane + 64 * j) * 4, d0 = e0 & 63;
                f32x4 x = *(const f32x4*)(P + 1536 + e0);
                if (d0 < 16) {
                    const bool first = d0 < 8;
                    const f32x4 pr = *(const f32x4*)(P + 1536 + (first ? e0 + 8 : e0 - 8));
                    rope4(tab, 16 + (d0 & 7), x, pr, first, x);
                }
                if (prompt) st_bf16x4(p.iq_b + (size_t)row * 512 + e0, x);
                else *(f32x4*)(p.iq + (size_t)row * 512 + e0) = x;
            }
            {
                const float x = P[2048 + lane];
                const float mu = wave_sum(x) * (1.f / 64.f);
                const float dv = x - mu;
                const float var = wave_sum(dv * dv) * (1.f / 64.f);
                const float xn = dv * rsqrtf(var + 1e-5f) * p.dsa_ik_g[lane] + p.dsa_ik_b[lane];
                const float other = __shfl_xor(xn, 8);
                float o = xn;
                if (lane < 16) {
                    const float c = tab[(16 + (lane & 7)) * 2], s = tab[(16 + (lane & 7)) * 2 + 1];
                    if (lane < 8) o = xn * c - other * s; else o = xn * c + other * s;
                }
                float* io = prompt ? (p.ik_prompt + (size_t)row * 64) : (p.ik_sample + (size_t)(row - NPR) * 64);
                io[lane] = o;
                if (prompt) p.ik_b[((size_t)b * LPAD + t) * 64 + lane] = f2bf(o);
            }
            if (lane < 8) p.iw[(size_t)row * 8 + lane] = P[2112 + lane] * 0.35355339059327373f;
        }
        lds_barrier();
        if (prompt) {
#pragma unroll
            for (int i = 0; i < 4; ++i) {
                const int ch = tid + 512 * i, rr = ch >> 3, c8 = (ch & 7) * 8;
                const uint4 v = *(const uint4*)(vt + rr * 72 + c8);
                *(uint4*)(p.vt_b + ((size_t)(b * 2 + (rr >> 7)) * 128 + (rr & 127)) * LPAD + t0 + c8) = v;
            }
        }
        lds_barrier();
    }
    for (int idx = bid * NTHR + tid_opaque(); idx < BATCH * (LPAD - LP) * 256; idx += nb * NTHR) {
        const int c = idx & 255, tp = (idx >> 8) % (LPAD - LP), bb = idx / ((LPAD - LP) * 256);
        const int t = LP + tp, kvh = c >> 7, d = c & 127;
        p.k_b[((size_t)(bb * 2 + kvh) * LPAD + t) * 128 + d] = 0;
        if (c < 64) p.ik_b[((size_t)bb * LPAD + t) * 64 + c] = 0;
        if (c < 65) p.maskT[((size_t)bb * 65 + c) * LPAD + t] = (c == 0) ? 1ull : 0ull;
    }
}

__device__ __forceinline__ const float* ik_row(const Params& p, bool prompt, int b, int s) {
    if (prompt) return p.ik_prompt + ((size_t)b * LP + s) * 64;
    if (s < PAST) { const int pg = p.page_table[b * 16 + (s >> 7)]; return p.cache_ik + ((size_t)pg * 128 + (s & 127)) * 64; }
    return p.ik_sample + ((size_t)b * DS + (s - PAST)) * 64;
}
__device__ __forceinline__ const float* kv_row(const float* own_p, const float* own_s, const float* cache, const int* page_table,
                                               bool prompt, int b, int s) {
    if (prompt) return own_p + ((size_t)b * LP + s) * 256;
    if (s < PAST) { const int pg = page_table[b * 16 + (s >> 7)]; return cache + ((size_t)pg * 128 + (s & 127)) * 256; }
    return own_s + ((size_t)b * DS + (s - PAST)) * 256;
}

template <bool PROMPT, int NREG>
__device__ __forceinline__ void select_emit(const float* sc, int qpos, int lane, unsigned long long* maskcol, int* selrow) {
    const unsigned long long ltmask = (1ull << lane) - 1ull;
    unsigned key[NREG];
    unsigned kmax = 0u, kmin = 0xffffffffu;
#pragma unroll
    for (int j = 0; j < NREG; ++j) {
        const int s = j * 64 + lane;
        const bool cand = (s >= 16 && s <= qpos);
        const float x = cand ? sc[s] : -INFINITY;
        const unsigned u = __float_as_uint(x);
        key[j] = (u & 0x80000000u) ? ~u : (u | 0x80000000u);
        kmax = max(kmax, key[j]);
        kmin = min(kmin, cand ? key[j] : 0xffffffffu);
    }
#pragma unroll
    for (int o = 1; o < 64; o <<= 1) { kmax = max(kmax, (unsigned)__shfl_xor((int)kmax, o)); kmin = min(kmin, (unsigned)__shfl_xor((int)kmin, o)); }
    unsigned lo = kmin, hi = kmax;
    bool exact = false;
    while (lo < hi) {
        const unsigned mid = lo + ((hi - lo) >> 1) + ((hi - lo) & 1u);
        int c = 0;
#pragma unroll
        for (int j = 0; j < NREG; ++j) c += __popcll(__ballot(key[j] >= mid));
        if (c >= 240) { lo = mid; if (c == 240) { exact = true; break; } } else hi = mid - 1u;
    }
    const unsigned T = lo;
    if (!PROMPT) { if (lane < 16) selrow[lane] = lane; }
    int base = 16;
    unsigned long long myword = 0ull, word64 = 0ull;
    if (exact) {
#pragma unroll
        for (int j = 0; j < NREG; ++j) {
            const bool take = key[j] >= T;
            unsigned long long m = __ballot(take);
            if (PROMPT) {
                if (j == 0) m |= 0xFFFFull;
                if (j < 64) { if (lane == j) myword = m; } else word64 = m;
            } else {
                if (take) selrow[base + __popcll(m & ltmask)] = j * 64 + lane;
                base += __popcll(m);
            }
        }
    } else {
        int cgt = 0;
#pragma unroll
        for (int j = 0; j < NREG; ++j) cgt += __popcll(__ballot(key[j] > T));
        const int need_eq = 240 - cgt;
        int erun = 0;
#pragma unroll
        for (int j = 0; j < NREG; ++j) {
            const bool gt = key[j] > T, eq = key[j] == T;
            const unsigned long long meq = __ballot(eq);
            const int rank = erun + __popcll(meq & ltmask);
            const bool take = gt || (eq && rank < need_eq);
            unsigned long long m = __ballot(take);
            if (PROMPT) {
                if (j == 0) m |= 0xFFFFull;
                if (j < 64) { if (lane == j) myword = m; } else word64 = m;
            } else {
                if (take) selrow[base + __popcll(m & ltmask)] = j * 64 + lane;
                base += __popcll(m);
            }
            erun += __popcll(meq);
        }
    }
    if (PROMPT) {
        if (NREG == 65) { maskcol[(size_t)lane * LPAD] = myword; if (lane == 0) maskcol[(size_t)64 * LPAD] = word64; }
        else { if (lane < NREG) maskcol[(size_t)lane * LPAD] = myword; else if (lane < 64) maskcol[(size_t)lane * LPAD] = 0ull; if (lane == 0) maskcol[(size_t)64 * LPAD] = 0ull; }
    }
}

__device__ __forceinline__ bf16x8 ld_f32x8_bf16(const float* p) {
    const f32x4 a = *(const f32x4*)p, b = *(const f32x4*)(p + 4);
    u32x4 q; q[0] = pk2(a[0], a[1]); q[1] = pk2(a[2], a[3]); q[2] = pk2(b[0], b[1]); q[3] = pk2(b[2], b[3]);
    return __builtin_bit_cast(bf16x8, q);
}
__device__ __forceinline__ void indexer_sample_unit(const Params& p, float* sc, int b, int tid) {
    const int lane = tid & 63, wave = tid >> 6;
    const int r = lane & 31, hh = lane >> 5;
    bf16x8 af[4];
    {
        const int e2 = r & 3, hb = (r >> 2) & 1, a = r >> 3;
        const int qi = 2 * hb + (a >> 1), head = 4 * (a & 1) + e2;
        const float* ap = p.iq + ((size_t)NPR + b * 4 + qi) * 512 + head * 64 + 8 * hh;
#pragma unroll
        for (int ks = 0; ks < 4; ++ks) af[ks] = ld_f32x8_bf16(ap + 16 * ks);
    }
    float wq[2][8];
#pragma unroll
    for (int ql = 0; ql < 2; ++ql) {
        const float* wp = p.iw + ((size_t)NPR + b * 4 + 2 * hh + ql) * 8;
        const f32x4 w0 = *(const f32x4*)wp, w1 = *(const f32x4*)(wp + 4);
#pragma unroll
        for (int e2 = 0; e2 < 4; ++e2) { wq[ql][e2] = w0[e2]; wq[ql][4 + e2] = w1[e2]; }
    }
    asm volatile("" :: "v"(af[0]), "v"(af[1]), "v"(af[2]), "v"(af[3]));
#pragma unroll
    for (int ql = 0; ql < 2; ++ql) asm volatile("" :: "v"(wq[ql][0]), "v"(wq[ql][1]), "v"(wq[ql][2]), "v"(wq[ql][3]), "v"(wq[ql][4]), "v"(wq[ql][5]), "v"(wq[ql][6]), "v"(wq[ql][7]));
    const float* kps[9];
#pragma unroll
    for (int i = 0; i < 9; ++i) {
        const int kt = wave + 8 * i;
        const int s = 32 * (kt < 65 ? kt : 64) + r;
        const float* kp;
        if (s < PAST) { const int pg = p.page_table[b * 16 + (s >> 7)]; kp = p.cache_ik + ((size_t)pg * 128 + (s & 127)) * 64; }
        else kp = p.ik_sample + ((size_t)b * DS + ((s - PAST) & 3)) * 64;
        kps[i] = kp + 8 * hh;
    }
    f32x4 nx[8];
#pragma unroll
    for (int ks = 0; ks < 4; ++ks) { nx[2 * ks] = *(const f32x4*)(kps[0] + 16 * ks); nx[2 * ks + 1] = *(const f32x4*)(kps[0] + 16 * ks + 4); }
#pragma unroll
    for (int i = 0; i < 9; ++i) {
        const int kt = wave + 8 * i;
        if (kt < 65) {
            const int s = 32 * kt + r;
            bf16x8 bq[4];
#pragma unroll
            for (int ks = 0; ks < 4; ++ks) {
                u32x4 q; q[0] = pk2(nx[2 * ks][0], nx[2 * ks][1]); q[1] = pk2(nx[2 * ks][2], nx[2 * ks][3]);
                q[2] = pk2(nx[2 * ks + 1][0], nx[2 * ks + 1][1]); q[3] = pk2(nx[2 * ks + 1][2], nx[2 * ks + 1][3]);
                bq[ks] = __builtin_bit_cast(bf16x8, q);
            }
            if (i + 1 < 9) {
#pragma unroll
                for (int ks = 0; ks < 4; ++ks) { nx[2 * ks] = *(const f32x4*)(kps[i + 1] + 16 * ks); nx[2 * ks + 1] = *(const f32x4*)(kps[i + 1] + 16 * ks + 4); }
            }
            f32x16 acc;
#pragma unroll
            for (int j = 0; j < 16; ++j) acc[j] = 0.f;
#pragma unroll
            for (int ks = 0; ks < 4; ++ks) acc = MFMA32(af[ks], bq[ks], acc);
#pragma unroll
            for (int ql = 0; ql < 2; ++ql) {
                float v = 0.f;
#pragma unroll
                for (int a2 = 0; a2 < 2; ++a2)
#pragma unroll
                    for (int e2 = 0; e2 < 4; ++e2) v += wq[ql][4 * a2 + e2] * fmaxf(acc[4 * (2 * ql + a2) + e2], 0.f);
                sc[(2 * hh + ql) * 2112 + s] = v;
            }
        }
    }
    lds_barrier();
    if (wave < 4) select_emit<false, 33>(sc + wave * 2112, PAST + wave, lane, nullptr, p.sel + ((size_t)NPR + b * 4 + wave) * 256);
    lds_barrier();
}

__device__ __forceinline__ void indexer_prompt_unit(const Params& p, float* sc, int b, int g8, int tid) {
    const int lane = tid & 63, wave = tid >> 6;
    const int r = lane & 31, hh = lane >> 5;
    const int t0 = g8 * 8;
    if (t0 < 256) {
        const int qpos = t0 + wave;
        unsigned long long* maskcol = p.maskT + (size_t)b * 65 * LPAD + qpos;
        for (int j = lane; j < 65; j += 64) {
            const int lo = j * 64;
            unsigned long long m = 0ull;
            if (qpos >= lo + 63) m = ~0ull; else if (qpos >= lo) m = (1ull << (qpos - lo + 1)) - 1ull;
            maskcol[(size_t)j * LPAD] = m;
        }
        return;
    }
    bf16x8 af[2][4];
    {
        const int e2 = r & 3, hb = (r >> 2) & 1, a = r >> 3;
        const int qi = 2 * hb + (a >> 1), head = 4 * (a & 1) + e2;
#pragma unroll
        for (int rt = 0; rt < 2; ++rt) {
            const bf16_t* ap = p.iq_b + ((size_t)b * LP + t0 + 4 * rt + qi) * 512 + head * 64 + 8 * hh;
#pragma unroll
            for (int ks = 0; ks < 4; ++ks) af[rt][ks] = *(const bf16x8*)(ap + 16 * ks);
        }
    }
    float wq[2][2][8];
#pragma unroll
    for (int rt = 0; rt < 2; ++rt)
#pragma unroll
        for (int ql = 0; ql < 2; ++ql) {
            const float* wp = p.iw + ((size_t)b * LP + t0 + 4 * rt + 2 * hh + ql) * 8;
            const f32x4 w0 = *(const f32x4*)wp, w1 = *(const f32x4*)(wp + 4);
#pragma unroll
            for (int e2 = 0; e2 < 4; ++e2) { wq[rt][ql][e2] = w0[e2]; wq[rt][ql][4 + e2] = w1[e2]; }
        }
    const int nkt = (t0 + 7) / 32 + 1;
    const bf16_t* kbase = p.ik_b + ((size_t)b * LPAD + r) * 64 + 8 * hh;
    bf16x8 bq[4], bn[4];
    {
        const int k1 = (wave + 8 < nkt) ? (wave + 8) : wave;
#pragma unroll
        for (int ks = 0; ks < 4; ++ks) { bq[ks] = *(const bf16x8*)(kbase + (size_t)wave * 32 * 64 + 16 * ks); bn[ks] = *(const bf16x8*)(kbase + (size_t)k1 * 32 * 64 + 16 * ks); }
    }
    asm volatile("" :: "v"(af[0][0]), "v"(af[0][1]), "v"(af[0][2]), "v"(af[0][3]), "v"(af[1][0]), "v"(af[1][1]), "v"(af[1][2]), "v"(af[1][3]));
#pragma unroll
    for (int rt = 0; rt < 2; ++rt)
#pragma unroll
        for (int ql = 0; ql < 2; ++ql) asm volatile("" :: "v"(wq[rt][ql][0]), "v"(wq[rt][ql][1]), "v"(wq[rt][ql][2]), "v"(wq[rt][ql][3]), "v"(wq[rt][ql][4]), "v"(wq[rt][ql][5]), "v"(wq[rt][ql][6]), "v"(wq[rt][ql][7]));
    for (int kt = wave; kt < nkt; kt += 8) {
        bf16x8 bn2[4];
        const int ktn = (kt + 16 < nkt) ? (kt + 16) : kt;
#pragma unroll
        for (int ks = 0; ks < 4; ++ks) bn2[ks] = *(const bf16x8*)(kbase + (size_t)ktn * 32 * 64 + 16 * ks);
#pragma unroll
        for (int rt = 0; rt < 2; ++rt) {
            f32x16 acc;
#pragma unroll
            for (int i = 0; i < 16; ++i) acc[i] = 0.f;
#pragma unroll
            for (int ks = 0; ks < 4; ++ks) acc = MFMA32(af[rt][ks], bq[ks], acc);
#pragma unroll
            for (int ql = 0; ql < 2; ++ql) {
                float s = 0.f;
#pragma unroll
                for (int a2 = 0; a2 < 2; ++a2)
#pragma unroll
                    for (int e2 = 0; e2 < 4; ++e2) s += wq[rt][ql][4 * a2 + e2] * fmaxf(acc[4 * (2 * ql + a2) + e2], 0.f);
                sc[(4 * rt + 2 * hh + ql) * 4160 + 32 * kt + r] = s;
            }
        }
#pragma unroll
        for (int ks = 0; ks < 4; ++ks) { bq[ks] = bn[ks]; bn[ks] = bn2[ks]; }
    }
    lds_barrier();
    {
        const int qpos = t0 + wave;
        if (t0 + 7 < 33 * 64) select_emit<true, 33>(sc + wave * 4160, qpos, lane, p.maskT + (size_t)b * 65 * LPAD + qpos, nullptr);
        else select_emit<true, 65>(sc + wave * 4160, qpos, lane, p.maskT + (size_t)b * 65 * LPAD + qpos, nullptr);
    }
    lds_barrier();
}

__device__ __forceinline__ void indexer_phase(const Params& p, char* smem, int bid, int nb, int rep = 0) {
    int* slot = (int*)(smem + LDS_BYTES - 32);
    for (;;) {
        const int tid = tid_opaque();
        unsigned zofs = 0; asm volatile("" : "+v"(zofs));
        float* sc = (float*)(smem + zofs);
        if (threadIdx.x == 0) *slot = (int)atomicAdd(p.bar + 3648 + 16 * rep, 1u);
        lds_barrier();
        const int u = *slot;
        lds_barrier();
        if (u >= DB + BATCH * 514) break;
        if (u < DB) {
            indexer_sample_unit(p, sc, u, tid);
        } else {
            const int v = u - DB;
            indexer_prompt_unit(p, sc, v & 3, 513 - (v >> 2), tid);
        }
    }
}

__device__ __forceinline__ void attn_sample_query(const Params& p, char* smem, int row) {
    float* qs = (float*)smem;
    float* ps = qs + 1024;
    const float** kptr = (const float**)(ps + 2048);
    const float** vptr = kptr + 256;
    float* red = (float*)(vptr + 256);
    const int tid = tid_opaque(), lane = tid & 63, wave = tid >> 6;
    const int b = (row - NPR) >> 2;
    qs[tid] = p.qr[(size_t)row * 1024 + tid];
    qs[tid + 512] = p.qr[(size_t)row * 1024 + 512 + tid];
    if (tid < 256) {
        const int s = p.sel[(size_t)row * 256 + tid];
        const float *kp, *vp;
        if (s < PAST) { const int pg = p.page_table[b * 16 + ((s < 0 ? 0 : s) >> 7)]; const size_t ro = ((size_t)pg * 128 + ((s < 0 ? 0 : s) & 127)) * 256; kp = p.cache_k + ro; vp = p.cache_v + ro; }
        else { const size_t ro = ((size_t)b * DS + (s - PAST)) * 256; kp = p.k_sample + ro; vp = p.v_sample + ro; }
        kptr[tid] = (s < 0) ? nullptr : kp;
        vptr[tid] = vp;
    }
    lds_barrier();
    {
        const int j = tid & 255, kvh = tid >> 8;
        const float* kp0 = kptr[j];
        const bool valid = kp0 != nullptr;
        const float* kp = (valid ? kp0 : vptr[j]) + kvh * 128;
        float d0 = 0.f, d1 = 0.f, d2 = 0.f, d3 = 0.f;
        const float* q0 = qs + (kvh * 4) * 128;
#pragma unroll 16
        for (int c = 0; c < 32; ++c) {
            const f32x4 kv = *(const f32x4*)(kp + c * 4);
            const f32x4 a0 = *(const f32x4*)(q0 + c * 4), a1 = *(const f32x4*)(q0 + 128 + c * 4), a2 = *(const f32x4*)(q0 + 256 + c * 4),
                        a3 = *(const f32x4*)(q0 + 384 + c * 4);
            d0 += kv[0] * a0[0] + kv[1] * a0[1] + kv[2] * a0[2] + kv[3] * a0[3];
            d1 += kv[0] * a1[0] + kv[1] * a1[1] + kv[2] * a1[2] + kv[3] * a1[3];
            d2 += kv[0] * a2[0] + kv[1] * a2[1] + kv[2] * a2[2] + kv[3] * a2[3];
            d3 += kv[0] * a3[0] + kv[1] * a3[1] + kv[2] * a3[2] + kv[3] * a3[3];
        }
        const float scl = 0.08838834764831845f;
        ps[(kvh * 4 + 0) * 256 + j] = valid ? d0 * scl : -INFINITY;
        ps[(kvh * 4 + 1) * 256 + j] = valid ? d1 * scl : -INFINITY;
        ps[(kvh * 4 + 2) * 256 + j] = valid ? d2 * scl : -INFINITY;
        ps[(kvh * 4 + 3) * 256 + j] = valid ? d3 * scl : -INFINITY;
    }
    lds_barrier();
    {
        float v[4]; float m = -INFINITY;
#pragma unroll
        for (int i = 0; i < 4; ++i) { v[i] = ps[wave * 256 + lane + 64 * i]; m = fmaxf(m, v[i]); }
        m = wave_max(m);
        float sum = 0.f;
#pragma unroll
        for (int i = 0; i < 4; ++i) { v[i] = __expf(v[i] - m); sum += v[i]; }
        sum = wave_sum(sum);
        const float inv = 1.f / sum;
#pragma unroll
        for (int i = 0; i < 4; ++i) ps[wave * 256 + lane + 64 * i] = v[i] * inv;
    }
    lds_barrier();
    {
        const int kvh = tid >> 8, kg = (tid >> 5) & 7, d4 = tid & 31;
        f32x4 acc[4];
#pragma unroll
        for (int g = 0; g < 4; ++g) acc[g] = (f32x4){0.f, 0.f, 0.f, 0.f};
#pragma unroll 16
        for (int i = 0; i < 32; ++i) {
            const int j = kg * 32 + i;
            const f32x4 vv = *(const f32x4*)(vptr[j] + kvh * 128 + d4 * 4);
#pragma unroll
            for (int g = 0; g < 4; ++g) acc[g] += vv * ps[(kvh * 4 + g) * 256 + j];
        }
#pragma unroll
        for (int g = 0; g < 4; ++g) *(f32x4*)(red + ((kg * 2 + kvh) * 4 + g) * 128 + d4 * 4) = acc[g];
    }
    lds_barrier();
    {
        const int h = wave, d = lane * 2;
        float o0 = 0.f, o1 = 0.f;
#pragma unroll
        for (int kg = 0; kg < 8; ++kg) { const f32x2 t = *(const f32x2*)(red + ((kg * 2 + (h >> 2)) * 4 + (h & 3)) * 128 + d); o0 += t[0]; o1 += t[1]; }
        *(unsigned*)(p.gated + (size_t)row * 1024 + h * 128 + d) = pk2(o0, o1);
    }
    lds_barrier();
}

constexpr int AT_K = 0, AT_V = 64 * 136, AT_ELEMS = 64 * 136 + 128 * 72;
__device__ __forceinline__ void attn_dense_unit(const Params& p, char* smem, int b, int kvh, int qb) {
    bf16_t* lds = (bf16_t*)smem;
    const int tid = tid_opaque(), lane = tid & 63, wave = tid >> 6;
    const int r = lane & 31, hh = lane >> 5;
    const int g = wave & 3, qs = wave >> 2;
    const int head = kvh * 4 + g;
    const int tq = 64 * qb + 32 * qs + r;
    const int tqc = (tq < LP) ? tq : (LP - 1);
    bf16x8 qf[8];
    {
        const bf16_t* qp = p.q_b + ((size_t)b * LP + tqc) * 1024 + head * 128 + 8 * hh;
#pragma unroll
        for (int ks = 0; ks < 8; ++ks) qf[ks] = *(const bf16x8*)(qp + 16 * ks);
    }
    f32x16 O[4];
#pragma unroll
    for (int i = 0; i < 4; ++i)
#pragma unroll
        for (int j = 0; j < 16; ++j) O[i][j] = 0.f;
    float mrun = -3.0e38f, lrun = 0.f;
    const bf16_t* Kg = p.k_b + ((size_t)(b * 2 + kvh) * LPAD) * 128;
    const bf16_t* Vg = p.vt_b + ((size_t)(b * 2 + kvh) * 128) * LPAD;
    const unsigned long long* mcol = p.maskT + (size_t)b * 65 * LPAD + tq;
    const int kc0 = tid, kc1 = tid + 512;
    uint4 sk0, sk1, sv0, sv1;
#define AT_GLOAD(kt_) do { const bf16_t* kg_ = Kg + (size_t)(kt_) * 64 * 128; const bf16_t* vg_ = Vg + (size_t)(kt_) * 64; \
        sk0 = *(const uint4*)(kg_ + (size_t)kc0 * 8); sk1 = *(const uint4*)(kg_ + (size_t)kc1 * 8); \
        sv0 = *(const uint4*)(vg_ + (size_t)(kc0 >> 3) * LPAD + (kc0 & 7) * 8); sv1 = *(const uint4*)(vg_ + (size_t)(kc1 >> 3) * LPAD + (kc1 & 7) * 8); } while (0)
#define AT_SSTORE(buf_) do { bf16_t* q_ = (buf_); \
        *(uint4*)(q_ + AT_K + (kc0 >> 4) * 136 + (kc0 & 15) * 8) = sk0; *(uint4*)(q_ + AT_K + (kc1 >> 4) * 136 + (kc1 & 15) * 8) = sk1; \
        *(uint4*)(q_ + AT_V + (kc0 >> 3) * 72 + (kc0 & 7) * 8) = sv0; *(uint4*)(q_ + AT_V + (kc1 >> 3) * 72 + (kc1 & 7) * 8) = sv1; } while (0)
    AT_GLOAD(0); AT_SSTORE(lds);
    unsigned long long mw_next = mcol[0];
    asm volatile("" :: "v"(qf[0]), "v"(qf[1]), "v"(qf[2]), "v"(qf[3]), "v"(qf[4]), "v"(qf[5]), "v"(qf[6]), "v"(qf[7]), "v"(mw_next));
    lds_barrier();
    for (int kt = 0; kt <= qb; ++kt) {
        unsigned zofs = 0; asm volatile("" : "+v"(zofs));
        bf16_t* cur = lds + (kt & 1) * AT_ELEMS + zofs;
        bf16_t* nxt = lds + ((kt + 1) & 1) * AT_ELEMS + zofs;
        const bool more = kt < qb;
        if (more) { AT_GLOAD(kt + 1); }
        const unsigned long long mw = mw_next;
        if (more) mw_next = mcol[(size_t)(kt + 1) * LPAD];
        f32x16 st[2];
#pragma unroll
        for (int j = 0; j < 16; ++j) { st[0][j] = 0.f; st[1][j] = 0.f; }
#pragma unroll
        for (int ks = 0; ks < 8; ++ks) {
            st[0] = MFMA32(*(const bf16x8*)(cur + AT_K + (r) * 136 + 16 * ks + 8 * hh), qf[ks], st[0]);
            st[1] = MFMA32(*(const bf16x8*)(cur + AT_K + (32 + r) * 136 + 16 * ks + 8 * hh), qf[ks], st[1]);
        }
        float mx = fmaxf(st[0][0], st[1][0]);
#pragma unroll
        for (int reg = 1; reg < 16; reg += 1) mx = fmaxf(mx, fmaxf(st[0][reg], st[1][reg]));
        mx = fmaxf(mx, __shfl_xor(mx, 32));
        const float mnew = (mx > mrun + 8.f) ? mx : mrun;
        if (__any(mnew != mrun)) {
            const float alpha = __builtin_amdgcn_exp2f(mrun - mnew);
            lrun *= alpha;
#pragma unroll
            for (int dt = 0; dt < 4; ++dt) O[dt] = O[dt] * alpha;
            mrun = mnew;
        }
        float psum = 0.f;
#pragma unroll
        for (int kk = 0; kk < 2; ++kk) {
            const int w = (int)((unsigned)(mw >> (32 * kk)) >> (4 * hh));
#pragma unroll
            for (int reg = 0; reg < 16; ++reg) {
                const int bit = (reg & 3) + 8 * (reg >> 2);
                const int keep = __builtin_amdgcn_sbfe(w, bit, 1);
                const float pv = __uint_as_float(__float_as_uint(__builtin_amdgcn_exp2f(st[kk][reg] - mrun)) & (unsigned)keep);
                st[kk][reg] = pv; psum += pv;
            }
        }
        lrun += psum;
        bf16x8 pb[2][2];
#pragma unroll
        for (int kk = 0; kk < 2; ++kk)
#pragma unroll
            for (int s = 0; s < 2; ++s) pb[kk][s] = pack_step(st[kk], s);
#pragma unroll
        for (int dt = 0; dt < 4; ++dt)
#pragma unroll
            for (int kk = 0; kk < 2; ++kk)
#pragma unroll
                for (int s = 0; s < 2; ++s)
                    O[dt] = MFMA32(frag_perm(cur + AT_V + (32 * dt + r) * 72 + 32 * kk + 16 * s + 4 * hh), pb[kk][s], O[dt]);
        if (more) { AT_SSTORE(nxt); }
        lds_barrier();
    }
    const float ltot = lrun + __shfl_xor(lrun, 32);
    const float inv = 1.f / ltot;
    if (tq < LP) {
        bf16_t* op = p.gated + ((size_t)b * LP + tq) * 1024 + head * 128;
#pragma unroll
        for (int dt = 0; dt < 4; ++dt)
#pragma unroll
            for (int g4 = 0; g4 < 4; ++g4) {
                f32x4 v;
#pragma unroll
                for (int e2 = 0; e2 < 4; ++e2) v[e2] = O[dt][4 * g4 + e2] * inv;
                st_bf16x4(op + 32 * dt + 8 * g4 + 4 * hh, v);
            }
    }
    lds_barrier();
}

__device__ __forceinline__ void attn_phase(const Params& p, char* smem, int bid, int nb, int rep = 0) {
    int* slot = (int*)(smem + LDS_BYTES - 32);
    for (;;) {
        if (threadIdx.x == 0) *slot = (int)atomicAdd(p.bar + 3584 + 16 * rep, 1u);
        lds_barrier();
        const int u = *slot;
        lds_barrier();
        if (u >= 520 + NSR) break;
        if (u < 520) attn_dense_unit(p, smem, (u & 7) >> 1, u & 1, 64 - (u >> 3));
        else attn_sample_query(p, smem, NPR + (u - 520));
    }
}

#define XB_TMO      128
#define XB_XCNT(j)  (256  + 64 * (j))
#define XB_XSUB(j)  (1280 + 64 * (j))
#define XB_XGEN(j)  (2304 + 64 * (j))
#define XB_TOP      3328
#define XB_TOPGEN   3392
#define XCD_BAR_WORDS 3456
#define XB_SPIN_CAP (1u << 18)
#define LAS __attribute__((address_space(3)))

__device__ __forceinline__ unsigned xb_ld(unsigned* p)              { return __hip_atomic_load(p, __ATOMIC_RELAXED, __HIP_MEMORY_SCOPE_AGENT); }
__device__ __forceinline__ unsigned xb_add(unsigned* p, unsigned v) { return __hip_atomic_fetch_add(p, v, __ATOMIC_RELAXED, __HIP_MEMORY_SCOPE_AGENT); }
__device__ __forceinline__ unsigned xb_xcc_id() { return (unsigned)__builtin_amdgcn_s_getreg((3 << 11) | 20) & 0xFu; }
#define XB_SPIN(cond, bar) do { unsigned _sp = 0; while (cond) { __builtin_amdgcn_s_sleep(1); \
    if ((++_sp & 255u) == 0u) { if (xb_ld(&(bar)[XB_TMO])) break; if (_sp > XB_SPIN_CAP) { atomicAdd(&(bar)[XB_TMO], 1u); break; } } } } while (0)

struct XcdBarrier {
    unsigned* bar; unsigned x;
    volatile LAS unsigned* st;
};

__device__ __forceinline__ XcdBarrier xcd_barrier_post(unsigned* bar, volatile LAS unsigned* st) {
    XcdBarrier b; b.bar = bar; b.x = xb_xcc_id(); b.st = st;
    if (threadIdx.x == 0) (void)xb_add(&bar[XB_XCNT(b.x)], 1u);
    return b;
}
__device__ __forceinline__ void xcd_barrier_complete(unsigned* bar, unsigned x, unsigned& nloc, unsigned& nx) {
    const unsigned G = gridDim.x * gridDim.y * gridDim.z;
    unsigned sum, cnt, mine, sp = 0u;
    for (;;) {
        sum = 0u; cnt = 0u; mine = 0u;
#pragma unroll
        for (unsigned j = 0; j < 16; ++j) { const unsigned c = xb_ld(&bar[XB_XCNT(j)]); sum += c; cnt += (c > 0u) ? 1u : 0u; mine = (j == x) ? c : mine; }
        if (sum == G) break;
        __builtin_amdgcn_s_sleep(1);
        if ((++sp & 255u) == 0u) { if (xb_ld(&bar[XB_TMO])) break; if (sp > XB_SPIN_CAP) { atomicAdd(&bar[XB_TMO], 1u); break; } }
    }
    nloc = mine > 0u ? mine : 1u; nx = cnt > 0u ? cnt : 1u;
}

__device__ __forceinline__ void xcd_barrier(const XcdBarrier& b) {
    asm volatile("s_waitcnt vmcnt(0)" ::: "memory");
    __syncthreads();
    if (threadIdx.x == 0) {
        unsigned* bar = b.bar;
        __builtin_amdgcn_s_waitcnt(0);
        unsigned nloc = b.st[0], nx = b.st[1];
        if (nloc == 0u) { xcd_barrier_complete(bar, b.x, nloc, nx); b.st[0] = nloc; b.st[1] = nx; }
        const unsigned old = xb_add(&bar[XB_XSUB(b.x)], 1u);
        const unsigned gen = old / nloc;
        if (old + 1u == (gen + 1u) * nloc) {
            __builtin_amdgcn_fence(__ATOMIC_RELEASE, "agent");
            asm volatile("s_waitcnt vmcnt(0)" ::: "memory");
            const unsigned og = xb_add(&bar[XB_TOP], 1u);
            const unsigned tg = og / nx;
            if (og + 1u == (tg + 1u) * nx) xb_add(&bar[XB_TOPGEN], 1u);
            else XB_SPIN(xb_ld(&bar[XB_TOPGEN]) == tg, bar);
            __builtin_amdgcn_fence(__ATOMIC_ACQUIRE, "agent");
            xb_add(&bar[XB_XGEN(b.x)], 1u);
            asm volatile("s_waitcnt vmcnt(0)" ::: "memory");
        } else {
            XB_SPIN(xb_ld(&bar[XB_XGEN(b.x)]) == gen, bar);
            __builtin_amdgcn_fence(__ATOMIC_ACQUIRE, "agent");
            asm volatile("s_waitcnt vmcnt(0)" ::: "memory");
        }
    }
    __syncthreads();
}


constexpr int NPHASE = 19;
template <int PH>
__device__ __forceinline__ void run_phase(const Params& p, char* smem, int bid, int nb, int rep = 0) {
    constexpr int MT = MPAD / 256;
    if constexpr (PH == 0) phase_prologue(p, smem, bid, nb);
    else if constexpr (PH == 1) gemm_big(p.hA, D, p.wt_gin, GIN_PAD, EpiGdnIn{p.mixed, p.z, p.ba}, smem, bid, nb);
    else if constexpr (PH == 2) gdn_stageA(p, smem, bid, nb);
    else if constexpr (PH == 3) gdn_seq_phase(p, smem, bid, nb, rep);
    else if constexpr (PH == 4) gdn_gate_phase(p, bid, nb);
    else if constexpr (PH == 5) gemm_n1024(p.gated, 2048, p.wt_gout, EpiResid{p.preln, p.hA}, EpiSlab{p.slab}, 8, smem, bid, nb);
    else if constexpr (PH == 6) ln_phase(p.preln, p.ln1_g, p.ln1_b, p.hB, nullptr, nullptr, p.slab, 8, p.hA, bid, nb);
    else if constexpr (PH == 7) gemm_big(p.hB, D, p.wt_w1, DFF, EpiRelu2{p.act}, smem, bid, nb);
    else if constexpr (PH == 8) gemm_n1024(p.act, DFF, p.wt_w2, EpiResid{p.preln, p.hB}, EpiSlab{p.slab}, 16, smem, bid, nb);
    else if constexpr (PH == 9) ln_phase(p.preln, p.ln2_g, p.ln2_b, p.hA, nullptr, nullptr, p.slab, 16, p.hB, bid, nb);
    else if constexpr (PH == 10) gemm_big(p.hA, D, p.wt_din, DIN_PAD, EpiF32{p.p1, DIN_PAD}, smem, bid, nb);
    else if constexpr (PH == 11) dsa_post_phase(p, smem, bid, nb);
    else if constexpr (PH == 12) indexer_phase(p, smem, bid, nb, rep);
    else if constexpr (PH == 13) attn_phase(p, smem, bid, nb, rep);
    else if constexpr (PH == 14) gemm_n1024(p.gated, D, p.wt_do, EpiResid{p.preln, p.hA}, EpiSlab{p.slab}, 4, smem, bid, nb);
    else if constexpr (PH == 15) ln_phase(p.preln, p.ln1_g + D, p.ln1_b + D, p.hB, nullptr, nullptr, p.slab, 4, p.hA, bid, nb);
    else if constexpr (PH == 16) gemm_big(p.hB, D, p.wt_w1 + (size_t)D * DFF, DFF, EpiRelu2{p.act}, smem, bid, nb);
    else if constexpr (PH == 17) gemm_n1024(p.act, DFF, p.wt_w2 + (size_t)D * DFF, EpiResid{p.preln, p.hB}, EpiSlab{p.slab}, 16, smem, bid, nb);
    else if constexpr (PH == 18) ln_phase(p.preln, p.ln2_g + D, p.ln2_b + D, nullptr, p.y_prompt, p.y_sample, p.slab, 16, p.hB, bid, nb);
}

template <int PH>
__global__ void __launch_bounds__(NTHR, 2) k_phase(Params p) {
    extern __shared__ __attribute__((aligned(16))) char smem[];
    run_phase<PH>(p, smem, blockIdx.x, gridDim.x);
}

template <int PH>
__device__ __forceinline__ void mega_run(const Params& p, char* smem, const XcdBarrier& bar) {
    run_phase<PH>(p, smem, blockIdx.x, gridDim.x);
#ifdef PROBE_MASK
    if constexpr ((PROBE_MASK >> PH) & 1) { xcd_barrier(bar); run_phase<PH>(p, smem, blockIdx.x, gridDim.x, 1); }
#endif
    if constexpr (PH + 1 < NPHASE) {
        xcd_barrier(bar);
        mega_run<PH + 1>(p, smem, bar);
    }
}
__global__ void __launch_bounds__(NTHR, 2) k_mega(Params p) {
    extern __shared__ __attribute__((aligned(16))) char smem[];
    volatile LAS unsigned* st = (volatile LAS unsigned*)(smem + LDS_BYTES - 16);
    if (threadIdx.x == 0) { st[0] = 0u; st[1] = 0u; st[2] = 0u; st[3] = 0u; }
    __syncthreads();
    XcdBarrier bar = xcd_barrier_post(p.bar, st);
    mega_run<0>(p, smem, bar);
}

template <int PH>
void launch_phase(const Params& p, hipStream_t stream) {
    static bool attr_done = false;
    if (!attr_done) {
        (void)hipFuncSetAttribute((const void*)k_phase<PH>, hipFuncAttributeMaxDynamicSharedMemorySize, LDS_BYTES);
        attr_done = true;
    }
    hipLaunchKernelGGL(k_phase<PH>, dim3(256), dim3(NTHR), LDS_BYTES, stream, p);
}
template <int PH>
void launch_all(const Params& p, hipStream_t stream) {
    launch_phase<PH>(p, stream);
    if constexpr (PH + 1 < NPHASE) launch_all<PH + 1>(p, stream);
}

}

extern "C" void kernel_launch(void* const* d_in, const int* in_sizes, int n_in, void* d_out, int out_size, void* d_ws, size_t ws_size,
                              hipStream_t stream) {
    Params p{};
    p.x_prompt = (const float*)d_in[0]; p.x_sample = (const float*)d_in[1]; p.state_gdn = (const float*)d_in[2];
    p.state_conv = (const float*)d_in[3]; p.cache_k = (const float*)d_in[4]; p.cache_v = (const float*)d_in[5];
    p.cache_ik = (const float*)d_in[6]; p.page_table = (const int*)d_in[7]; p.meta = (const float*)d_in[8];
    p.ln1_g = (const float*)d_in[9]; p.ln1_b = (const float*)d_in[10]; p.ln2_g = (const float*)d_in[11]; p.ln2_b = (const float*)d_in[12];
    p.mlp_w1 = (const float*)d_in[13]; p.mlp_w2 = (const float*)d_in[14]; p.gdn_w_in = (const float*)d_in[15];
    p.gdn_conv_w = (const float*)d_in[16]; p.gdn_a_log = (const float*)d_in[17]; p.gdn_dt_bias = (const float*)d_in[18];
    p.gdn_norm_w = (const float*)d_in[19]; p.gdn_w_out = (const float*)d_in[20]; p.dsa_w_in = (const float*)d_in[21];
    p.dsa_ik_g = (const float*)d_in[22]; p.dsa_ik_b = (const float*)d_in[23]; p.dsa_w_o = (const float*)d_in[24];
    float* o = (float*)d_out;
    p.y_prompt = o; o += (size_t)BATCH * SEQ * D;
    p.y_sample = o; o += (size_t)NSR * D;
    p.gs_prompt = o; o += (size_t)BATCH * 16 * 128 * 128;
    p.gc_prompt = o; o += (size_t)BATCH * 3 * 4096;
    p.gs_sample = o; o += (size_t)DB * 16 * 128 * 128;
    p.gc_sample = o; o += (size_t)DB * 3 * 4096;
    p.k_prompt = o; o += (size_t)NPR * 256;
    p.v_prompt = o; o += (size_t)NPR * 256;
    p.ik_prompt = o; o += (size_t)NPR * 64;
    p.k_sample = o; o += (size_t)NSR * 256;
    p.v_sample = o; o += (size_t)NSR * 256;
    p.ik_sample = o; o += (size_t)NSR * 64;
    char* w = (char*)d_ws;
    auto take = [&](size_t bytes) { char* r = w; w += (bytes + 255) & ~(size_t)255; return r; };
    p.bar = (unsigned*)take(16384);
    p.wt_gin = (bf16_t*)take((size_t)GIN_PAD * D * 2);
    p.wt_gout = (bf16_t*)take((size_t)D * 2048 * 2);
    p.wt_w1 = (bf16_t*)take((size_t)2 * D * DFF * 2);
    p.wt_w2 = (bf16_t*)take((size_t)2 * D * DFF * 2);
    p.wt_din = (bf16_t*)take((size_t)DIN_PAD * D * 2);
    p.wt_do = (bf16_t*)take((size_t)D * D * 2);
    p.hA = (bf16_t*)take((size_t)MPAD * D * 2);
    p.hB = (bf16_t*)take((size_t)MPAD * D * 2);
    p.preln = (float*)take((size_t)MPAD * D * 4);
    p.mixed = (bf16_t*)take((size_t)MPAD * 4096 * 2);
    p.z = (bf16_t*)take((size_t)MPAD * 2048 * 2);
    p.ba = (float*)take((size_t)MPAD * 32 * 4);
    p.gated = (bf16_t*)take((size_t)MPAD * 2048 * 2);
    p.act = (bf16_t*)take((size_t)MPAD * DFF * 2);
    p.p1 = (float*)take((size_t)MPAD * DIN_PAD * 4);
    p.qr = (float*)take((size_t)MPAD * 1024 * 4);
    p.iq = (float*)take((size_t)MPAD * 512 * 4);
    p.iw = (float*)take((size_t)MPAD * 8 * 4);
    p.sel = (int*)take((size_t)MPAD * 256 * 4);
    p.g_o = (bf16_t*)take((size_t)NPR * 2048 * 2);
    p.rope_tab = (float*)take((size_t)LP * 24 * 2 * 4);
    p.slab = (float*)take((size_t)16 * 768 * 1024 * 4);
    p.q_b = (bf16_t*)take((size_t)NPR * 1024 * 2);
    p.k_b = (bf16_t*)take((size_t)BATCH * 2 * LPAD * 128 * 2);
    p.vt_b = (bf16_t*)take((size_t)BATCH * 2 * 128 * LPAD * 2);
    p.iq_b = (bf16_t*)take((size_t)NPR * 512 * 2);
    p.ik_b = (bf16_t*)take((size_t)BATCH * LPAD * 64 * 2);
    p.maskT = (unsigned long long*)take((size_t)BATCH * 65 * LPAD * 8);
    p.g_dec = (float*)take((size_t)NCU * 4);
    p.g_u = (float*)p.act;
    p.g_negw = (bf16_t*)p.p1;
    p.g_qg = p.g_negw + (size_t)NCU * 8192;
    p.g_kdT = (bf16_t*)p.qr;
    p.g_aqk = (bf16_t*)p.iq;
    if ((size_t)(w - (char*)d_ws) > ws_size) { fprintf(stderr, "kernel_launch: workspace too small (%zu needed, %zu given)\n", (size_t)(w - (char*)d_ws), ws_size); return; }
#if MEGA
    static int grid = 0;
    if (grid == 0) {
        int dev = 0, cus = 0;
        if (hipGetDevice(&dev) != hipSuccess || hipDeviceGetAttribute(&cus, hipDeviceAttributeMultiprocessorCount, dev) != hipSuccess || cus <= 0) cus = 256;
        (void)hipFuncSetAttribute((const void*)k_mega, hipFuncAttributeMaxDynamicSharedMemorySize, LDS_BYTES);
        grid = cus;
    }
    (void)hipMemsetAsync(p.bar, 0, 16384, stream);
    hipLaunchKernelGGL(k_mega, dim3(grid), dim3(NTHR), LDS_BYTES, stream, p);
#else
    launch_all<0>(p, stream);
#endif
}
```

Before: 2.599 ms.

## Widen GEMM epilogues to bf16x8, store intermediates in bf16, retune GDN/indexer/attention loops

Permutes B-row staging so each lane owns 8 contiguous output columns and writes 16-byte bf16 stores. The pre-LN residual and DSA in-projection intermediates change from fp32 to bf16 to cut memory traffic. The GDN stage computes K·K and K·Q together, packs the A matrix into a paired layout, and skips padding work on the tail chunk. The indexer unrolls two key tiles per iteration and adds finer top-k select variants, and attention folds the running max into the MFMA init and widens the grouping constant. Storing intermediates in bf16 risks precision loss, and the many layout changes in producers and consumers must stay consistent.

```diff
diff --git a/kernel.hip b/kernel.hip
--- a/kernel.hip
+++ b/kernel.hip
@@ -222,9 +222,10 @@
 
 namespace pg8 {
 #define PG8_LAS __attribute__((address_space(3)))
-constexpr int BM = 256, BK = 64, HALF = 128, HTB = HALF * BK * 2  , STAGE_BYTES = 8 * HTB, NXCD = 8, WGM = 8;
+constexpr int BM = 256, BK = 64, HALF = 128, HTB = HALF * BK * 2  , STAGE_BYTES = 8 * HTB, NXCD = 8, WGM = 16;
 __device__ __forceinline__ int lds_byte(int r, int c) { const int st = (r >> 4) * 2 + (c >> 5), rr = r & 15, cc = c & 31, ob = rr * 64 + cc * 2; return st * 1024 + (ob ^ (((ob >> 9) & 1) << 5)); }
 __device__ __forceinline__ void stage_rc(int b, int& R, int& C) { const int st = b / 1024, sb = b % 1024, swz = sb ^ (((sb >> 9) & 1) << 5); R = (st >> 1) * 16 + swz / 64; C = (st & 1) * 32 + (swz % 64) / 2; }
+__device__ __forceinline__ int perm32(int rho) { const int n = rho >> 4, i = rho & 15; return 8 * (i >> 2) + 4 * n + (i & 3); }
 struct Unit { int pm, pn, pk; };
 struct Gemm { const bf16_t* A; const bf16_t* Bt; int K; int splits; };
 struct StaticOrder {
@@ -244,7 +245,8 @@
     const int K = g.K, Kp = K / g.splits, nt = Kp / BK;
     unsigned voffA[2], voffB[2];
 #pragma unroll
-    for (int i = 0; i < 2; ++i) { int R, C; stage_rc(tid * 16 + i * 8192, R, C); voffA[i] = (unsigned)(R * K + C) * 2u; voffB[i] = voffA[i]; }
+    for (int i = 0; i < 2; ++i) { int R, C; stage_rc(tid * 16 + i * 8192, R, C); const int Rb = (R & ~31) + perm32(R & 31);
+        voffA[i] = (unsigned)(R * K + C) * 2u; voffB[i] = (unsigned)(Rb * K + C) * 2u; }
     const size_t kstep = (size_t)(BK * 2);
     const size_t hstep = (size_t)HALF * K * 2;
     const size_t tstep = 2 * hstep;
@@ -312,9 +314,7 @@
             for (int m = 0; m < 4; ++m)
 #pragma unroll
                 for (int bj = 0; bj < 2; ++bj)
-#pragma unroll
-                    for (int n = 0; n < 2; ++n)
-                        E(cur.pm * BM + ai * HALF + wr * 64 + m * 16 + fr, cur.pn * BM + bj * HALF + wc * 32 + n * 16 + 4 * fq, acc[ai][bj][m][n], cur.pk);
+                    E(cur.pm * BM + ai * HALF + wr * 64 + m * 16 + fr, cur.pn * BM + bj * HALF + wc * 32 + 8 * fq, acc[ai][bj][m][0], acc[ai][bj][m][1], cur.pk);
         if (!has_next) break;
 #pragma unroll
         for (int a = 0; a < 2; ++a)
@@ -355,38 +355,44 @@
     pg8::gemm_phase((PG8_LAS unsigned char*)smem, pg8::Gemm{A, Bt, K, splits}, S2, e2);
 }
 
+__device__ __forceinline__ void st_bf16x8(bf16_t* p, f32x4 a, f32x4 b) {
+    u32x4 w; w[0] = pk2(a[0], a[1]); w[1] = pk2(a[2], a[3]); w[2] = pk2(b[0], b[1]); w[3] = pk2(b[2], b[3]);
+    *(u32x4*)p = w;
+}
 struct EpiGdnIn {
     bf16_t *mixed, *z; float* ba;
-    __device__ __forceinline__ void operator()(int row, int col, f32x4 v, int = 0) const {
-        if (col < 4096) st_bf16x4(mixed + (size_t)row * 4096 + col, v);
-        else if (col < 6144) st_bf16x4(z + (size_t)row * 2048 + (col - 4096), v);
-        else if (col < 6176) *(f32x4*)(ba + (size_t)row * 32 + (col - 6144)) = v;
+    __device__ __forceinline__ void operator()(int row, int col, f32x4 v0, f32x4 v1, int = 0) const {
+        if (col < 4096) st_bf16x8(mixed + (size_t)row * 4096 + col, v0, v1);
+        else if (col < 6144) st_bf16x8(z + (size_t)row * 2048 + (col - 4096), v0, v1);
+        else if (col < 6176) { *(f32x4*)(ba + (size_t)row * 32 + (col - 6144)) = v0; *(f32x4*)(ba + (size_t)row * 32 + (col - 6144) + 4) = v1; }
     }
 };
 struct EpiResid {
     float* out; const bf16_t* h;
-    __device__ __forceinline__ void operator()(int row, int col, f32x4 v, int = 0) const {
-        const f32x4 r = ld_bf16x4(h + (size_t)row * D + col);
-        *(f32x4*)(out + (size_t)row * D + col) = v + r * ALPHA;
+    __device__ __forceinline__ void operator()(int row, int col, f32x4 v0, f32x4 v1, int = 0) const {
+        const uint4 hr = *(const uint4*)(h + (size_t)row * D + col);
+        const f32x4 r0 = cvt_bf16x4(make_uint2(hr.x, hr.y)), r1 = cvt_bf16x4(make_uint2(hr.z, hr.w));
+        st_bf16x8((bf16_t*)out + (size_t)row * D + col, v0 + r0 * ALPHA, v1 + r1 * ALPHA);
     }
 };
 struct EpiSlab {
     float* slab;
-    __device__ __forceinline__ void operator()(int row, int col, f32x4 v, int pk) const {
-        *(f32x4*)(slab + ((size_t)pk * 768 + (row - 16384)) * D + col) = v;
+    __device__ __forceinline__ void operator()(int row, int col, f32x4 v0, f32x4 v1, int pk) const {
+        float* o = slab + ((size_t)pk * 768 + (row - 16384)) * D + col;
+        *(f32x4*)o = v0; *(f32x4*)(o + 4) = v1;
     }
 };
 struct EpiRelu2 {
     bf16_t* act;
-    __device__ __forceinline__ void operator()(int row, int col, f32x4 v, int = 0) const {
-#pragma unroll
-        for (int e = 0; e < 4; ++e) { const float r = fmaxf(v[e], 0.f); v[e] = r * r; }
-        st_bf16x4(act + (size_t)row * DFF + col, v);
+    __device__ __forceinline__ void operator()(int row, int col, f32x4 v0, f32x4 v1, int = 0) const {
+#pragma unroll
+        for (int e = 0; e < 4; ++e) { const float r = fmaxf(v0[e], 0.f); v0[e] = r * r; const float q = fmaxf(v1[e], 0.f); v1[e] = q * q; }
+        st_bf16x8(act + (size_t)row * DFF + col, v0, v1);
     }
 };
-struct EpiF32 {
-    float* out; int ld;
-    __device__ __forceinline__ void operator()(int row, int col, f32x4 v, int = 0) const { *(f32x4*)(out + (size_t)row * ld + col) = v; }
+struct EpiBf16 {
+    bf16_t* out; int ld;
+    __device__ __forceinline__ void operator()(int row, int col, f32x4 v0, f32x4 v1, int = 0) const { st_bf16x8(out + (size_t)row * ld + col, v0, v1); }
 };
 
 __device__ __forceinline__ void ln_phase(const float* X, const float* __restrict__ g, const float* __restrict__ bta, bf16_t* Hout,
@@ -399,7 +405,7 @@
         f32x4 v[4]; float s = 0.f;
         if (row < 16384) {
 #pragma unroll
-            for (int j = 0; j < 4; ++j) v[j] = *(const f32x4*)(X + (size_t)row * D + j * 256 + lane * 4);
+            for (int j = 0; j < 4; ++j) v[j] = ld_bf16x4((const bf16_t*)X + (size_t)row * D + j * 256 + lane * 4);
         } else {
 #pragma unroll
             for (int j = 0; j < 4; ++j) v[j] = ld_bf16x4(hres + (size_t)row * D + j * 256 + lane * 4) * ALPHA;
@@ -565,15 +571,26 @@
         float* sekd = segc + 64;
         float* srk = sekd + 64;
         const int u = base + grp;
-        const int h = u & 15, n = (u >> 4) % NCH, b = u / (16 * NCH);
+        const bool tail = base >= 4096;
+        const int h = u & 15, n = tail ? 64 : ((u >> 4) & 63), b = tail ? ((u - 4096) >> 4) : (u >> 10);
         const int kh = h >> 1;
         const size_t su = (size_t)((b * 16 + h) * NCH + n);
         const int t0 = n * 64;
-        {
+        if (tail && wg > 0) {
             const int cq = lane & 31, tsel = lane >> 5;
             const int tl0 = 16 * wg + 8 * tsel;
 #pragma unroll
-            for (int part = 0; part < 3; ++part) {
+            for (int i = 0; i < 8; ++i) {
+                *(uint2*)(Qb + (tl0 + i) * 136 + cq * 4) = make_uint2(0u, 0u);
+                *(uint2*)(Kb + (tl0 + i) * 136 + cq * 4) = make_uint2(0u, 0u);
+                *(uint2*)(Vb + (tl0 + i) * 136 + cq * 4) = make_uint2(0u, 0u);
+            }
+        } else {
+            const int cq = lane & 31, tsel = lane >> 5;
+            const int tl0 = 16 * wg + 8 * tsel;
+#pragma unroll
+            for (int pp = 0; pp < 2; ++pp) {
+                const int part = pp ? 2 : grp;
                 const int chb = ((part == 0) ? (kh * 128) : (part == 1) ? (1024 + kh * 128) : (2048 + h * 128)) + cq * 4;
                 f32x4 cw[4];
 #pragma unroll
@@ -602,11 +619,13 @@
                         for (int i = 0; i < 8; ++i) ssv[i] += __shfl_xor(ssv[i], o);
                 }
                 bf16_t* dst = (part == 0) ? Qb : (part == 1) ? Kb : Vb;
+                bf16_t* dst2 = (bf16_t*)((char*)dst + (grp ? -SA_GROUP_BYTES : SA_GROUP_BYTES));
 #pragma unroll
                 for (int i = 0; i < 8; ++i) {
                     f32x4 y = yv[i];
                     if (part < 2) y = y * (rsqrtf(ssv[i] + 1e-6f) * ((part == 0) ? 0.08838834764831845f : 1.f));
                     st_bf16x4(dst + (tl0 + i) * 136 + cq * 4, y);
+                    if (part < 2) st_bf16x4(dst2 + (tl0 + i) * 136 + cq * 4, y);
                 }
             }
         }
@@ -633,36 +652,39 @@
             const int r = lane & 31, hh = lane >> 5;
             const int c = 32 * tj + r;
             const float gcc = sgc[c], bc = sbeta[c];
-#pragma unroll
-            for (int which = 0; which < 2; ++which) {
-                f32x16 acc;
-#pragma unroll
-                for (int i = 0; i < 16; ++i) acc[i] = 0.f;
+            f32x16 acck, accq;
+#pragma unroll
+            for (int i = 0; i < 16; ++i) { acck[i] = 0.f; accq[i] = 0.f; }
+            {
                 const bf16_t* Ap = Kb + (32 * ti + r) * 136 + 8 * hh;
-                const bf16_t* Bp = (which ? Qb : Kb) + (32 * tj + r) * 136 + 8 * hh;
-#pragma unroll
-                for (int ks = 0; ks < 8; ++ks) acc = MFMA32(*(const bf16x8*)(Ap + 16 * ks), *(const bf16x8*)(Bp + 16 * ks), acc);
-                if (which == 0) {
-#pragma unroll
-                    for (int reg = 0; reg < 16; ++reg) {
-                        const int cp = 32 * ti + crow(reg, hh);
+                const bf16_t* Bk = Kb + (32 * tj + r) * 136 + 8 * hh;
+                const bf16_t* Bq = Qb + (32 * tj + r) * 136 + 8 * hh;
+#pragma unroll
+                for (int ks = 0; ks < 8; ++ks) {
+                    const bf16x8 a = *(const bf16x8*)(Ap + 16 * ks);
+                    acck = MFMA32(a, *(const bf16x8*)(Bk + 16 * ks), acck);
+                    accq = MFMA32(a, *(const bf16x8*)(Bq + 16 * ks), accq);
+                }
+            }
+#pragma unroll
+            for (int reg = 0; reg < 16; ++reg) {
+                const int cp = 32 * ti + crow(reg, hh);
+                const float dcy = __expf(fminf(gcc - sgc[cp], 0.f));
+                Am[(c >> 1) * 136 + cp * 2 + (c & 1)] = (cp < c) ? (bc * acck[reg] * dcy) : 0.f;
+            }
+            {
+                bf16_t* aq = p.g_aqk + su * 4096 + (size_t)(((ti * 2 + tj) * 4) * 2 * 32) * 4 + (size_t)(hh * 32 + r) * 4;
+#pragma unroll
+                for (int g4 = 0; g4 < 4; ++g4) {
+                    const int cp0 = 32 * ti + 8 * g4 + 4 * hh;
+                    f32x4 v;
+#pragma unroll
+                    for (int e2 = 0; e2 < 4; ++e2) {
+                        const int cp = cp0 + e2;
                         const float dcy = __expf(fminf(gcc - sgc[cp], 0.f));
-                        Am[c * 68 + cp] = (cp < c) ? (bc * acc[reg] * dcy) : 0.f;
+                        v[e2] = (cp <= c) ? (accq[4 * g4 + e2] * dcy) : 0.f;
                     }
-                } else {
-                    bf16_t* aq = p.g_aqk + su * 4096 + (size_t)c * 64;
-#pragma unroll
-                    for (int g4 = 0; g4 < 4; ++g4) {
-                        const int cp0 = 32 * ti + 8 * g4 + 4 * hh;
-                        f32x4 v;
-#pragma unroll
-                        for (int e2 = 0; e2 < 4; ++e2) {
-                            const int cp = cp0 + e2;
-                            const float dcy = __expf(fminf(gcc - sgc[cp], 0.f));
-                            v[e2] = (cp <= c) ? (acc[4 * g4 + e2] * dcy) : 0.f;
-                        }
-                        st_bf16x4(aq + cp0, v);
-                    }
+                    st_bf16x4(aq + (size_t)g4 * (2 * 32 * 4), v);
                 }
             }
         }
@@ -686,7 +708,7 @@
 #pragma unroll
                 for (int i = 0; i < 8; ++i) v[i] = bf2f(Kb[(c0 + i) * 136 + d]) * sekd[c0 + i];
                 uint4 o; o.x = pk2(v[0], v[1]); o.y = pk2(v[2], v[3]); o.z = pk2(v[4], v[5]); o.w = pk2(v[6], v[7]);
-                *(uint4*)(p.g_kdT + su * 8192 + d * 64 + c0) = o;
+                *(uint4*)(p.g_kdT + su * 8192 + (size_t)item * 8) = o;
             }
         }
         lds_barrier();
@@ -699,21 +721,25 @@
             for (int i = 0; i < 64; ++i) x[i] = bf2f(src[i * 136]) * rs[i];
 #pragma unroll
             for (int i0 = 0; i0 < 64; i0 += 4) {
-                float a0 = x[i0], a1 = x[i0 + 1], a2 = x[i0 + 2], a3 = x[i0 + 3];
+                if (tail && i0 >= 16) continue;
+                f32x2 a01 = {x[i0], x[i0 + 1]}, a23 = {x[i0 + 2], x[i0 + 3]};
+                const float* P0 = Am + (i0 >> 1) * 136;
+                const float* P1 = P0 + 136;
 #pragma unroll
                 for (int j4 = 0; j4 < i0; j4 += 4) {
-                    const f32x4 r0 = *(const f32x4*)(Am + (i0) * 68 + j4), r1 = *(const f32x4*)(Am + (i0 + 1) * 68 + j4);
-                    const f32x4 r2 = *(const f32x4*)(Am + (i0 + 2) * 68 + j4), r3 = *(const f32x4*)(Am + (i0 + 3) * 68 + j4);
-                    a0 -= r0[0] * x[j4]; a1 -= r1[0] * x[j4]; a2 -= r2[0] * x[j4]; a3 -= r3[0] * x[j4];
-                    a0 -= r0[1] * x[j4 + 1]; a1 -= r1[1] * x[j4 + 1]; a2 -= r2[1] * x[j4 + 1]; a3 -= r3[1] * x[j4 + 1];
-                    a0 -= r0[2] * x[j4 + 2]; a1 -= r1[2] * x[j4 + 2]; a2 -= r2[2] * x[j4 + 2]; a3 -= r3[2] * x[j4 + 2];
-                    a0 -= r0[3] * x[j4 + 3]; a1 -= r1[3] * x[j4 + 3]; a2 -= r2[3] * x[j4 + 3]; a3 -= r3[3] * x[j4 + 3];
+                    const f32x4 q0 = *(const f32x4*)(P0 + 2 * j4), q1 = *(const f32x4*)(P0 + 2 * j4 + 4);
+                    const f32x4 q2 = *(const f32x4*)(P1 + 2 * j4), q3 = *(const f32x4*)(P1 + 2 * j4 + 4);
+                    a01 -= (f32x2){q0[0], q0[1]} * x[j4]; a23 -= (f32x2){q2[0], q2[1]} * x[j4];
+                    a01 -= (f32x2){q0[2], q0[3]} * x[j4 + 1]; a23 -= (f32x2){q2[2], q2[3]} * x[j4 + 1];
+                    a01 -= (f32x2){q1[0], q1[1]} * x[j4 + 2]; a23 -= (f32x2){q3[0], q3[1]} * x[j4 + 2];
+                    a01 -= (f32x2){q1[2], q1[3]} * x[j4 + 3]; a23 -= (f32x2){q3[2], q3[3]} * x[j4 + 3];
                     if ((j4 & 12) == 12) asm volatile("" ::: "memory");
                 }
-                const f32x4 t1 = *(const f32x4*)(Am + (i0 + 1) * 68 + i0), t2v = *(const f32x4*)(Am + (i0 + 2) * 68 + i0), t3 = *(const f32x4*)(Am + (i0 + 3) * 68 + i0);
-                a1 -= t1[0] * a0;
-                a2 -= t2v[0] * a0; a2 -= t2v[1] * a1;
-                a3 -= t3[0] * a0; a3 -= t3[1] * a1; a3 -= t3[2] * a2;
+                const f32x4 l0 = *(const f32x4*)(P0 + 2 * i0), l1 = *(const f32x4*)(P1 + 2 * i0), l2 = *(const f32x4*)(P1 + 2 * i0 + 4);
+                const float a0 = a01[0];
+                const float a1 = a01[1] - l0[1] * a0;
+                const float a2 = a23[0] - l1[0] * a0 - l1[2] * a1;
+                const float a3 = a23[1] - l1[1] * a0 - l1[3] * a1 - l2[1] * a2;
                 x[i0] = a0; x[i0 + 1] = a1; x[i0 + 2] = a2; x[i0 + 3] = a3;
                 asm volatile("" ::: "memory");
             }
@@ -758,9 +784,12 @@
         *(uint4*)(q_ + GB_NW + (ch2 >> 4) * 136 + (ch2 & 15) * 8) = P##2; *(uint4*)(q_ + GB_NW + (ch3 >> 4) * 136 + (ch3 & 15) * 8) = P##3; \
         *(uint4*)(q_ + GB_QG + (ch0 >> 4) * 136 + (ch0 & 15) * 8) = P##4; *(uint4*)(q_ + GB_QG + (ch1 >> 4) * 136 + (ch1 & 15) * 8) = P##5; \
         *(uint4*)(q_ + GB_QG + (ch2 >> 4) * 136 + (ch2 & 15) * 8) = P##6; *(uint4*)(q_ + GB_QG + (ch3 >> 4) * 136 + (ch3 & 15) * 8) = P##7; \
-        *(uint4*)(q_ + GB_KD + (ch0 >> 3) * 72 + (ch0 & 7) * 8) = P##8; *(uint4*)(q_ + GB_KD + (ch1 >> 3) * 72 + (ch1 & 7) * 8) = P##9; \
-        *(uint4*)(q_ + GB_KD + (ch2 >> 3) * 72 + (ch2 & 7) * 8) = P##10; *(uint4*)(q_ + GB_KD + (ch3 >> 3) * 72 + (ch3 & 7) * 8) = P##11; \
-        *(uint4*)(q_ + GB_AQ + (ch0 >> 3) * 72 + (ch0 & 7) * 8) = P##12; *(uint4*)(q_ + GB_AQ + (ch1 >> 3) * 72 + (ch1 & 7) * 8) = P##13; } while (0)
+        *(uint4*)(q_ + GB_KD + (ch0 & 127) * 72 + (ch0 >> 7) * 8) = P##8; *(uint4*)(q_ + GB_KD + (ch1 & 127) * 72 + (ch1 >> 7) * 8) = P##9; \
+        *(uint4*)(q_ + GB_KD + (ch2 & 127) * 72 + (ch2 >> 7) * 8) = P##10; *(uint4*)(q_ + GB_KD + (ch3 & 127) * 72 + (ch3 >> 7) * 8) = P##11; \
+        GB_AQ_ST(q_, ch0, P##12); GB_AQ_ST(q_, ch1, P##13); } while (0)
+#define GB_AQ_ST(q_, ch_, v_) do { const int pq_ = 2 * (ch_), r_ = pq_ & 31, hh_ = (pq_ >> 5) & 1, g4_ = (pq_ >> 6) & 3, tl_ = pq_ >> 8; \
+        bf16_t* d_ = (q_) + GB_AQ + (32 * (tl_ & 1) + r_) * 72 + 32 * (tl_ >> 1) + 8 * g4_ + 4 * hh_; \
+        *(uint2*)d_ = make_uint2((v_).x, (v_).y); *(uint2*)(d_ + 72) = make_uint2((v_).z, (v_).w); } while (0)
 #define GB_ULOAD(n_) do { const float* up_ = p.g_u + (su0 + (n_)) * 8192 + 32 * wave + r; \
         _Pragma("unroll") for (int reg_ = 0; reg_ < 16; ++reg_) { un0[reg_] = up_[(crow(reg_, hh)) * 128]; un1[reg_] = up_[(32 + crow(reg_, hh)) * 128]; } } while (0)
     if (loader) {
@@ -810,21 +839,23 @@
             for (int ct = 0; ct < 2; ++ct)
 #pragma unroll
                 for (int s = 0; s < 2; ++s) vb[ct][s] = pack_step(vn[ct], s);
-#pragma unroll
-            for (int s = 0; s < 2; ++s) {
-                o[0] = MFMA32(frag_perm(cur + GB_AQ + (r) * 72 + 16 * s + 4 * hh), vb[0][s], o[0]);
-                o[1] = MFMA32(frag_perm(cur + GB_AQ + (32 + r) * 72 + 16 * s + 4 * hh), vb[0][s], o[1]);
-                o[1] = MFMA32(frag_perm(cur + GB_AQ + (32 + r) * 72 + 32 + 16 * s + 4 * hh), vb[1][s], o[1]);
-            }
-#pragma unroll
-            for (int dt = 0; dt < 4; ++dt) {
-                S[dt] = S[dt] * dec;
-#pragma unroll
-                for (int ckt = 0; ckt < 2; ++ckt)
-#pragma unroll
-                    for (int s = 0; s < 2; ++s)
+            {
+                o[1] = MFMA32(frag_perm(cur + GB_AQ + (32 + r) * 72 + 4 * hh), vb[0][0], o[1]);
+                o[0] = MFMA32(frag_perm(cur + GB_AQ + (r) * 72 + 4 * hh), vb[0][0], o[0]);
+                o[1] = MFMA32(frag_perm(cur + GB_AQ + (32 + r) * 72 + 16 + 4 * hh), vb[0][1], o[1]);
+                o[0] = MFMA32(frag_perm(cur + GB_AQ + (r) * 72 + 16 + 4 * hh), vb[0][1], o[0]);
+                o[1] = MFMA32(frag_perm(cur + GB_AQ + (32 + r) * 72 + 32 + 4 * hh), vb[1][0], o[1]);
+                o[1] = MFMA32(frag_perm(cur + GB_AQ + (32 + r) * 72 + 32 + 16 + 4 * hh), vb[1][1], o[1]);
+            }
+#pragma unroll
+            for (int dt = 0; dt < 4; ++dt) S[dt] = S[dt] * dec;
+#pragma unroll
+            for (int ckt = 0; ckt < 2; ++ckt)
+#pragma unroll
+                for (int s = 0; s < 2; ++s)
+#pragma unroll
+                    for (int dt = 0; dt < 4; ++dt)
                         S[dt] = MFMA32(frag_perm(cur + GB_KD + (32 * dt + r) * 72 + 32 * ckt + 16 * s + 4 * hh), vb[ckt][s], S[dt]);
-            }
             asm volatile("" :: "v"(un0), "v"(un1), "v"(dec_next));
 #pragma unroll
             for (int ct = 0; ct < 2; ++ct)
@@ -904,20 +935,22 @@
 }
 __device__ __forceinline__ void dsa_post_phase(const Params& p, char* smem, int bid, int nb) {
     bf16_t* vt = (bf16_t*)smem;
-    for (int u = bid; u < BATCH * 65 + 8; u += nb) {
+    for (int u = bid; u < 260 + NSR / 8; u += nb) {
         const int tid = tid_opaque(); const int lane = tid & 63, wave = tid >> 6;
-        const bool prompt = u < BATCH * 65;
-        const int b = prompt ? (u / 65) : 0, t0 = prompt ? (u % 65) * 64 : 0;
-        for (int r8 = 0; r8 < 8; ++r8) {
+        const bool prompt = u < 260;
+        const int b = prompt ? ((u < 256) ? (u >> 6) : (u - 256)) : 0, t0 = prompt ? ((u < 256) ? (u & 63) * 64 : 4096) : 0;
+        const int nr8 = prompt ? 8 : 1;
+        for (int r8 = 0; r8 < nr8; ++r8) {
             const int tl = wave * 8 + r8;
+            const int tlp = (tl & ~12) | ((tl & 4) << 1) | ((tl & 8) >> 1);
             const int t = t0 + tl;
             const bool rvalid = prompt ? (t < LP) : true;
-            const int row = prompt ? (b * LP + t) : (NPR + (u - BATCH * 65) * 64 + tl);
+            const int row = prompt ? (b * LP + t) : (NPR + (u - 260) * 8 + wave);
             if (!rvalid) {
-                for (int e = lane; e < 256; e += 64) vt[e * 72 + tl] = 0;
+                for (int e = lane; e < 256; e += 64) vt[e * 72 + tlp] = 0;
                 continue;
             }
-            const float* P = p.p1 + (size_t)row * DIN_PAD;
+            const bf16_t* P = (const bf16_t*)p.p1 + (size_t)row * DIN_PAD;
             const int pos = prompt ? t : (PAST + ((row - NPR) & 3));
             const float* tab = p.rope_tab + (size_t)pos * 48;
             float* kout = prompt ? (p.k_prompt + (size_t)row * 256) : (p.k_sample + (size_t)(row - NPR) * 256);
@@ -925,10 +958,10 @@
 #pragma unroll
             for (int j = 0; j < 5; ++j) {
                 const int e0 = (lane + 64 * j) * 4, d0 = e0 & 127;
-                f32x4 x = *(const f32x4*)(P + e0);
+                f32x4 x = ld_bf16x4(P + e0);
                 if (d0 < 32) {
                     const bool first = d0 < 16;
-                    const f32x4 pr = *(const f32x4*)(P + (first ? e0 + 16 : e0 - 16));
+                    const f32x4 pr = ld_bf16x4(P + (first ? e0 + 16 : e0 - 16));
                     rope4(tab, d0 & 15, x, pr, first, x);
                 }
                 if (j < 4) {
@@ -942,27 +975,27 @@
             }
             {
                 const int e0 = lane * 4;
-                const f32x4 x = *(const f32x4*)(P + 1280 + e0);
+                const f32x4 x = ld_bf16x4(P + 1280 + e0);
                 *(f32x4*)(vout + e0) = x;
                 if (prompt) {
 #pragma unroll
-                    for (int i = 0; i < 4; ++i) vt[(e0 + i) * 72 + tl] = f2bf(x[i]);
+                    for (int i = 0; i < 4; ++i) vt[(e0 + i) * 72 + tlp] = f2bf(x[i]);
                 }
             }
 #pragma unroll
             for (int j = 0; j < 2; ++j) {
                 const int e0 = (lane + 64 * j) * 4, d0 = e0 & 63;
-                f32x4 x = *(const f32x4*)(P + 1536 + e0);
+                f32x4 x = ld_bf16x4(P + 1536 + e0);
                 if (d0 < 16) {
                     const bool first = d0 < 8;
-                    const f32x4 pr = *(const f32x4*)(P + 1536 + (first ? e0 + 8 : e0 - 8));
+                    const f32x4 pr = ld_bf16x4(P + 1536 + (first ? e0 + 8 : e0 - 8));
                     rope4(tab, 16 + (d0 & 7), x, pr, first, x);
                 }
                 if (prompt) st_bf16x4(p.iq_b + (size_t)row * 512 + e0, x);
                 else *(f32x4*)(p.iq + (size_t)row * 512 + e0) = x;
             }
             {
-                const float x = P[2048 + lane];
+                const float x = bf2f(P[2048 + lane]);
                 const float mu = wave_sum(x) * (1.f / 64.f);
                 const float dv = x - mu;
                 const float var = wave_sum(dv * dv) * (1.f / 64.f);
@@ -977,7 +1010,7 @@
                 io[lane] = o;
                 if (prompt) p.ik_b[((size_t)b * LPAD + t) * 64 + lane] = f2bf(o);
             }
-            if (lane < 8) p.iw[(size_t)row * 8 + lane] = P[2112 + lane] * 0.35355339059327373f;
+            if (lane < 8) p.iw[(size_t)row * 8 + lane] = bf2f(P[2112 + lane]) * 0.35355339059327373f;
         }
         lds_barrier();
         if (prompt) {
@@ -1198,47 +1231,68 @@
         }
     const int nkt = (t0 + 7) / 32 + 1;
     const bf16_t* kbase = p.ik_b + ((size_t)b * LPAD + r) * 64 + 8 * hh;
-    bf16x8 bq[4], bn[4];
-    {
-        const int k1 = (wave + 8 < nkt) ? (wave + 8) : wave;
-#pragma unroll
-        for (int ks = 0; ks < 4; ++ks) { bq[ks] = *(const bf16x8*)(kbase + (size_t)wave * 32 * 64 + 16 * ks); bn[ks] = *(const bf16x8*)(kbase + (size_t)k1 * 32 * 64 + 16 * ks); }
+    bf16x8 bq[2][4], bn[2][4];
+#pragma unroll
+    for (int j = 0; j < 2; ++j) {
+        const int kt = wave + 8 * j, ktc = (kt < nkt) ? kt : (nkt - 1);
+#pragma unroll
+        for (int ks = 0; ks < 4; ++ks) bq[j][ks] = *(const bf16x8*)(kbase + (size_t)ktc * 32 * 64 + 16 * ks);
     }
     asm volatile("" :: "v"(af[0][0]), "v"(af[0][1]), "v"(af[0][2]), "v"(af[0][3]), "v"(af[1][0]), "v"(af[1][1]), "v"(af[1][2]), "v"(af[1][3]));
 #pragma unroll
     for (int rt = 0; rt < 2; ++rt)
 #pragma unroll
         for (int ql = 0; ql < 2; ++ql) asm volatile("" :: "v"(wq[rt][ql][0]), "v"(wq[rt][ql][1]), "v"(wq[rt][ql][2]), "v"(wq[rt][ql][3]), "v"(wq[rt][ql][4]), "v"(wq[rt][ql][5]), "v"(wq[rt][ql][6]), "v"(wq[rt][ql][7]));
-    for (int kt = wave; kt < nkt; kt += 8) {
-        bf16x8 bn2[4];
-        const int ktn = (kt + 16 < nkt) ? (kt + 16) : kt;
-#pragma unroll
-        for (int ks = 0; ks < 4; ++ks) bn2[ks] = *(const bf16x8*)(kbase + (size_t)ktn * 32 * 64 + 16 * ks);
-#pragma unroll
-        for (int rt = 0; rt < 2; ++rt) {
-            f32x16 acc;
-#pragma unroll
-            for (int i = 0; i < 16; ++i) acc[i] = 0.f;
-#pragma unroll
-            for (int ks = 0; ks < 4; ++ks) acc = MFMA32(af[rt][ks], bq[ks], acc);
-#pragma unroll
-            for (int ql = 0; ql < 2; ++ql) {
-                float s = 0.f;
-#pragma unroll
-                for (int a2 = 0; a2 < 2; ++a2)
-#pragma unroll
-                    for (int e2 = 0; e2 < 4; ++e2) s += wq[rt][ql][4 * a2 + e2] * fmaxf(acc[4 * (2 * ql + a2) + e2], 0.f);
-                sc[(4 * rt + 2 * hh + ql) * 4160 + 32 * kt + r] = s;
-            }
-        }
-#pragma unroll
-        for (int ks = 0; ks < 4; ++ks) { bq[ks] = bn[ks]; bn[ks] = bn2[ks]; }
+    for (int kt0 = wave; kt0 < nkt; kt0 += 16) {
+#pragma unroll
+        for (int j = 0; j < 2; ++j) {
+            const int kt = kt0 + 16 + 8 * j, ktc = (kt < nkt) ? kt : (nkt - 1);
+#pragma unroll
+            for (int ks = 0; ks < 4; ++ks) bn[j][ks] = *(const bf16x8*)(kbase + (size_t)ktc * 32 * 64 + 16 * ks);
+        }
+        f32x16 acc[2][2];
+#pragma unroll
+        for (int j = 0; j < 2; ++j)
+#pragma unroll
+            for (int rt = 0; rt < 2; ++rt)
+#pragma unroll
+                for (int i = 0; i < 16; ++i) acc[j][rt][i] = 0.f;
+#pragma unroll
+        for (int ks = 0; ks < 4; ++ks)
+#pragma unroll
+            for (int j = 0; j < 2; ++j)
+#pragma unroll
+                for (int rt = 0; rt < 2; ++rt) acc[j][rt] = MFMA32(af[rt][ks], bq[j][ks], acc[j][rt]);
+#pragma unroll
+        for (int j = 0; j < 2; ++j) {
+            const int kt = kt0 + 8 * j;
+            if (kt < nkt) {
+#pragma unroll
+                for (int rt = 0; rt < 2; ++rt)
+#pragma unroll
+                    for (int ql = 0; ql < 2; ++ql) {
+                        float s = 0.f;
+#pragma unroll
+                        for (int a2 = 0; a2 < 2; ++a2)
+#pragma unroll
+                            for (int e2 = 0; e2 < 4; ++e2) s += wq[rt][ql][4 * a2 + e2] * fmaxf(acc[j][rt][4 * (2 * ql + a2) + e2], 0.f);
+                        sc[(4 * rt + 2 * hh + ql) * 4160 + 32 * kt + r] = s;
+                    }
+            }
+        }
+#pragma unroll
+        for (int j = 0; j < 2; ++j)
+#pragma unroll
+            for (int ks = 0; ks < 4; ++ks) bq[j][ks] = bn[j][ks];
     }
     lds_barrier();
     {
         const int qpos = t0 + wave;
-        if (t0 + 7 < 33 * 64) select_emit<true, 33>(sc + wave * 4160, qpos, lane, p.maskT + (size_t)b * 65 * LPAD + qpos, nullptr);
-        else select_emit<true, 65>(sc + wave * 4160, qpos, lane, p.maskT + (size_t)b * 65 * LPAD + qpos, nullptr);
+        unsigned long long* mc = p.maskT + (size_t)b * 65 * LPAD + qpos;
+        if (t0 + 7 < 17 * 64) select_emit<true, 17>(sc + wave * 4160, qpos, lane, mc, nullptr);
+        else if (t0 + 7 < 33 * 64) select_emit<true, 33>(sc + wave * 4160, qpos, lane, mc, nullptr);
+        else if (t0 + 7 < 49 * 64) select_emit<true, 49>(sc + wave * 4160, qpos, lane, mc, nullptr);
+        else select_emit<true, 65>(sc + wave * 4160, qpos, lane, mc, nullptr);
     }
     lds_barrier();
 }
@@ -1366,7 +1420,7 @@
     for (int i = 0; i < 4; ++i)
 #pragma unroll
         for (int j = 0; j < 16; ++j) O[i][j] = 0.f;
-    float mrun = -3.0e38f, lrun = 0.f;
+    float mrun = 0.f, lrun = 0.f;
     const bf16_t* Kg = p.k_b + ((size_t)(b * 2 + kvh) * LPAD) * 128;
     const bf16_t* Vg = p.vt_b + ((size_t)(b * 2 + kvh) * 128) * LPAD;
     const unsigned long long* mcol = p.maskT + (size_t)b * 65 * LPAD + tq;
@@ -1391,8 +1445,11 @@
         const unsigned long long mw = mw_next;
         if (more) mw_next = mcol[(size_t)(kt + 1) * LPAD];
         f32x16 st[2];
-#pragma unroll
-        for (int j = 0; j < 16; ++j) { st[0][j] = 0.f; st[1][j] = 0.f; }
+        {
+            const float ninit = -mrun;
+#pragma unroll
+            for (int j = 0; j < 16; ++j) { st[0][j] = ninit; st[1][j] = ninit; }
+        }
 #pragma unroll
         for (int ks = 0; ks < 8; ++ks) {
             st[0] = MFMA32(*(const bf16x8*)(cur + AT_K + (r) * 136 + 16 * ks + 8 * hh), qf[ks], st[0]);
@@ -1402,39 +1459,48 @@
 #pragma unroll
         for (int reg = 1; reg < 16; reg += 1) mx = fmaxf(mx, fmaxf(st[0][reg], st[1][reg]));
         mx = fmaxf(mx, __shfl_xor(mx, 32));
-        const float mnew = (mx > mrun + 8.f) ? mx : mrun;
-        if (__any(mnew != mrun)) {
-            const float alpha = __builtin_amdgcn_exp2f(mrun - mnew);
-            lrun *= alpha;
-#pragma unroll
-            for (int dt = 0; dt < 4; ++dt) O[dt] = O[dt] * alpha;
-            mrun = mnew;
-        }
-        float psum = 0.f;
+        const bool move = (kt == 0) || (mx > 8.f);
+        if (__any(move)) {
+            const float delta = move ? mx : 0.f;
+            if (kt > 0) {
+                const float alpha = __builtin_amdgcn_exp2f(-delta);
+                lrun *= alpha;
+#pragma unroll
+                for (int dt = 0; dt < 4; ++dt) O[dt] = O[dt] * alpha;
+            }
+            mrun += delta;
+#pragma unroll
+            for (int reg = 0; reg < 16; ++reg) { st[0][reg] -= delta; st[1][reg] -= delta; }
+        }
+        f32x2 psum2 = {0.f, 0.f};
 #pragma unroll
         for (int kk = 0; kk < 2; ++kk) {
             const int w = (int)((unsigned)(mw >> (32 * kk)) >> (4 * hh));
 #pragma unroll
-            for (int reg = 0; reg < 16; ++reg) {
-                const int bit = (reg & 3) + 8 * (reg >> 2);
-                const int keep = __builtin_amdgcn_sbfe(w, bit, 1);
-                const float pv = __uint_as_float(__float_as_uint(__builtin_amdgcn_exp2f(st[kk][reg] - mrun)) & (unsigned)keep);
-                st[kk][reg] = pv; psum += pv;
-            }
-        }
-        lrun += psum;
+            for (int reg = 0; reg < 16; reg += 2) {
+                int keep0, keep1;
+                asm("v_bfe_i32 %0, %1, %2, 1" : "=v"(keep0) : "v"(w), "n"((reg & 3) + 8 * (reg >> 2)));
+                asm("v_bfe_i32 %0, %1, %2, 1" : "=v"(keep1) : "v"(w), "n"(((reg + 1) & 3) + 8 * ((reg + 1) >> 2)));
+                f32x2 pv;
+                pv[0] = __uint_as_float(__float_as_uint(__builtin_amdgcn_exp2f(st[kk][reg])) & (unsigned)keep0);
+                pv[1] = __uint_as_float(__float_as_uint(__builtin_amdgcn_exp2f(st[kk][reg + 1])) & (unsigned)keep1);
+                st[kk][reg] = pv[0]; st[kk][reg + 1] = pv[1];
+                psum2 += pv;
+            }
+        }
+        lrun += psum2[0] + psum2[1];
         bf16x8 pb[2][2];
 #pragma unroll
         for (int kk = 0; kk < 2; ++kk)
 #pragma unroll
             for (int s = 0; s < 2; ++s) pb[kk][s] = pack_step(st[kk], s);
 #pragma unroll
-        for (int dt = 0; dt < 4; ++dt)
-#pragma unroll
-            for (int kk = 0; kk < 2; ++kk)
-#pragma unroll
-                for (int s = 0; s < 2; ++s)
-                    O[dt] = MFMA32(frag_perm(cur + AT_V + (32 * dt + r) * 72 + 32 * kk + 16 * s + 4 * hh), pb[kk][s], O[dt]);
+        for (int kk = 0; kk < 2; ++kk)
+#pragma unroll
+            for (int s = 0; s < 2; ++s)
+#pragma unroll
+                for (int dt = 0; dt < 4; ++dt)
+                    O[dt] = MFMA32(*(const bf16x8*)(cur + AT_V + (32 * dt + r) * 72 + 32 * kk + 16 * s + 8 * hh), pb[kk][s], O[dt]);
         if (more) { AT_SSTORE(nxt); }
         lds_barrier();
     }
@@ -1552,7 +1618,7 @@
     else if constexpr (PH == 7) gemm_big(p.hB, D, p.wt_w1, DFF, EpiRelu2{p.act}, smem, bid, nb);
     else if constexpr (PH == 8) gemm_n1024(p.act, DFF, p.wt_w2, EpiResid{p.preln, p.hB}, EpiSlab{p.slab}, 16, smem, bid, nb);
     else if constexpr (PH == 9) ln_phase(p.preln, p.ln2_g, p.ln2_b, p.hA, nullptr, nullptr, p.slab, 16, p.hB, bid, nb);
-    else if constexpr (PH == 10) gemm_big(p.hA, D, p.wt_din, DIN_PAD, EpiF32{p.p1, DIN_PAD}, smem, bid, nb);
+    else if constexpr (PH == 10) gemm_big(p.hA, D, p.wt_din, DIN_PAD, EpiBf16{(bf16_t*)p.p1, DIN_PAD}, smem, bid, nb);
     else if constexpr (PH == 11) dsa_post_phase(p, smem, bid, nb);
     else if constexpr (PH == 12) indexer_phase(p, smem, bid, nb, rep);
     else if constexpr (PH == 13) attn_phase(p, smem, bid, nb, rep);
```

Measured after the change: 2.352 ms. 9.5% less time.
